# Optimization experiments

Measured on AMD Instinct MI355X. Metric: run time of the kernel, lower is better.

## Reference

```python
"""Two layers of a hybrid parallel-head-group backbone for a diffusion / flow-matching generator.

Inputs:
  x      (BATCH, SEQ, D_MODEL)      noisy latent tokens on a flattened grid (row = t // GRID_W, col = t % GRID_W)
  c      (BATCH, D_MODEL)           per-sample conditioning vector (timestep + pooled condition)
  ctx    (BATCH, CTX_LEN, D_MODEL)  context tokens, an un-noised prefix processed by the same layer weights
  c_ctx  (D_MODEL,)                 learned constant conditioning vector for context tokens
  plus per-layer parameters stacked on a leading DEPTH axis.
Output:
  (BATCH, SEQ, D_MODEL) latent stream after DEPTH layers.

Each layer: macaron half-step SwiGLU FFN -> parallel head-group token mixing
(Conformer conv | FNet 2-D Fourier | 2-D neighbourhood attention | banded sliding-window GQA with sink)
-> macaron half-step SwiGLU FFN. Every sub-layer: RMSNorm -> adaLN shift/scale -> f -> RMSNorm -> adaLN gate -> residual.
"""
import jax, jax.numpy as jnp
from jax import lax
import numpy as np

D_MODEL = 1024
BATCH = 16
SEQ = 2048
DEPTH = 2

CTX_LEN = 256
GRID_W = 64
MIX_WIDTH = D_MODEL
GROUP_W = MIX_WIDTH // 4
HEAD_DIM = 64
CONV_CH = GROUP_W
CONV_K = 31
FNET_GROUPS = GROUP_W // HEAD_DIM
NAT_HEADS = GROUP_W // HEAD_DIM
NAT_MAX_ROWS = 8
NAT_COLS = 16
NAT_QC = 16
NAT_KC = NAT_QC + NAT_COLS
SWA_Q_HEADS = GROUP_W // HEAD_DIM
SWA_KV_HEADS = 2
SWA_WINDOW = 128
SWA_BLOCK = 128
ROPE_BASE = 10000.0
FFN_DIM = 2816
MACARON_W = 0.5
N_MOD = 9
EPS = 1e-6
NEG = -1e30
IN_WIDTHS = (2 * CONV_CH, GROUP_W,
             NAT_HEADS * HEAD_DIM, NAT_HEADS * HEAD_DIM, NAT_HEADS * HEAD_DIM,
             SWA_Q_HEADS * HEAD_DIM, SWA_KV_HEADS * HEAD_DIM, SWA_KV_HEADS * HEAD_DIM)
IN_DIM = sum(IN_WIDTHS)
IN_SPLITS = tuple(int(v) for v in np.cumsum(IN_WIDTHS)[:-1])


def rms_norm(x, g):
    x32 = x.astype(jnp.float32)
    y = x32 * lax.rsqrt(jnp.mean(x32 * x32, axis=-1, keepdims=True) + EPS)
    return (y * g.astype(jnp.float32)).astype(x.dtype)


def modulate(x, shift, scale):
    return x * (1 + scale) + shift


def ffn_sublayer(x, shift, scale, gate, g_pre, g_post, w1, w3, w2):
    h = modulate(rms_norm(x, g_pre), shift, scale)
    y = (jax.nn.silu(h @ w1) * (h @ w3)) @ w2
    return x + MACARON_W * gate * rms_norm(y, g_post)


def split_heads(t, nh):
    return t.reshape(t.shape[0], t.shape[1], nh, t.shape[-1] // nh)


def conformer_conv(u, w, b, ln_g, ln_b):
    a = u[..., :CONV_CH] * jax.nn.sigmoid(u[..., CONV_CH:])
    y = lax.conv_general_dilated(a, w[:, None, :], window_strides=(1,),
                                 padding=[(CONV_K // 2, CONV_K // 2)],
                                 dimension_numbers=('NWC', 'WIO', 'NWC'),
                                 feature_group_count=CONV_CH) + b
    y32 = y.astype(jnp.float32)
    mu = jnp.mean(y32, axis=-1, keepdims=True)
    var = jnp.mean(jnp.square(y32 - mu), axis=-1, keepdims=True)
    yn = (y32 - mu) * lax.rsqrt(var + EPS) * ln_g.astype(jnp.float32) + ln_b.astype(jnp.float32)
    return jax.nn.silu(yn).astype(u.dtype)


def fourier_mix(u):
    b, n, _ = u.shape
    z = u.astype(jnp.float32).reshape(b, n, FNET_GROUPS, -1)
    y = jnp.fft.fft2(z, axes=(1, 3), norm='ortho').real
    return y.reshape(b, n, -1).astype(u.dtype)


def rope_1d(x, pos):
    half = x.shape[-1] // 2
    inv = ROPE_BASE ** (-jnp.arange(half, dtype=jnp.float32) / half)
    ang = pos[:, None] * inv[None, :]
    cos = jnp.cos(ang)[:, None, :]
    sin = jnp.sin(ang)[:, None, :]
    x1, x2 = x[..., :half], x[..., half:]
    return jnp.concatenate([x1 * cos - x2 * sin, x1 * sin + x2 * cos], axis=-1)


def axial_rope(x, rows, cols):
    x32 = x.astype(jnp.float32)
    h = x.shape[-1] // 2
    return jnp.concatenate([rope_1d(x32[..., :h], rows), rope_1d(x32[..., h:], cols)], axis=-1).astype(x.dtype)


def nat_geometry(rows):
    wr = min(NAT_MAX_ROWS, rows)
    ncb = GRID_W // NAT_QC
    r = np.arange(rows)
    rs = np.clip(r - wr // 2, 0, rows - wr)
    kr = rs[:, None] + np.arange(wr)[None, :]
    cb = np.clip(np.arange(ncb) * NAT_QC - NAT_COLS // 2, 0, GRID_W - NAT_KC)
    kc = cb[:, None] + np.arange(NAT_KC)[None, :]
    qc = np.arange(ncb)[:, None] * NAT_QC + np.arange(NAT_QC)[None, :]
    ws = np.clip(qc - NAT_COLS // 2, 0, GRID_W - NAT_COLS)
    col_ok = (kc[:, None, :] >= ws[..., None]) & (kc[:, None, :] < ws[..., None] + NAT_COLS)
    idx = kr[:, None, :, None] * GRID_W + kc[None, :, None, :]
    dr = kr - r[:, None] + NAT_MAX_ROWS - 1
    dc = np.clip(kc[:, None, :] - qc[..., None] + NAT_COLS - 1, 0, 2 * NAT_COLS - 2)
    return wr, idx, col_ok, dr, dc


def nat_attention(q, k, v, kx, vx, rel_bias):
    b, n, h, d = q.shape
    rows = n // GRID_W
    ncb = GRID_W // NAT_QC
    wr, idx, col_ok, dr, dc = nat_geometry(rows)
    nj = wr * NAT_KC
    qb = q.reshape(b, rows, ncb, NAT_QC, h, d)
    flat = jnp.asarray(idx.reshape(-1))
    kb = jnp.take(k, flat, axis=1).reshape(b, rows, ncb, nj, h, d)
    vb = jnp.take(v, flat, axis=1).reshape(b, rows, ncb, nj, h, d)
    bias = rel_bias.astype(jnp.float32)[:, dr[:, None, None, :, None], dc[None, :, :, None, :]]
    bias = jnp.where(col_ok[None, None, :, :, None, :], bias, NEG)
    bias = bias.reshape(h, rows, ncb, NAT_QC, nj).transpose(1, 2, 0, 3, 4)
    scale = d ** -0.5
    s_loc = jnp.einsum('brcqhd,brcjhd->brchqj', qb, kb).astype(jnp.float32) * scale + bias
    s_ctx = jnp.einsum('brcqhd,blhd->brchql', qb, kx).astype(jnp.float32) * scale
    p = jax.nn.softmax(jnp.concatenate([s_loc, s_ctx], axis=-1), axis=-1).astype(v.dtype)
    o = (jnp.einsum('brchqj,brcjhd->brcqhd', p[..., :nj], vb)
         + jnp.einsum('brchql,blhd->brcqhd', p[..., nj:], vx))
    return o.reshape(b, n, h * d)


def band_attention(q, k, v, kx, vx, sink):
    b, n, hq, d = q.shape
    hkv = k.shape[2]
    g = hq // hkv
    nb = n // SWA_BLOCK
    nl = kx.shape[1]
    qb = q.reshape(b, nb, SWA_BLOCK, hkv, g, d)

    def band(t):
        tp = jnp.pad(t, ((0, 0), (SWA_BLOCK, SWA_BLOCK), (0, 0), (0, 0))).reshape(b, nb + 2, SWA_BLOCK, hkv, d)
        return jnp.concatenate([tp[:, :-2], tp[:, 1:-1], tp[:, 2:]], axis=2)

    kb, vb = band(k), band(v)
    nj = 3 * SWA_BLOCK
    rel = np.arange(nj)[None, :] - SWA_BLOCK - np.arange(SWA_BLOCK)[:, None]
    kpos = (np.arange(nb)[:, None] - 1) * SWA_BLOCK + np.arange(nj)[None, :]
    ok = (np.abs(rel) <= SWA_WINDOW)[None] & ((kpos >= 0) & (kpos < n))[:, None, :]
    scale = d ** -0.5
    s_loc = jnp.einsum('bnqkgd,bnjkd->bnkgqj', qb, kb).astype(jnp.float32) * scale
    s_loc = jnp.where(ok[None, :, None, None], s_loc, NEG)
    s_ctx = jnp.einsum('bnqkgd,blkd->bnkgql', qb, kx).astype(jnp.float32) * scale
    s_sink = jnp.broadcast_to(sink.astype(jnp.float32).reshape(hkv, g)[None, None, :, :, None, None],
                              s_loc.shape[:-1] + (1,))
    p = jax.nn.softmax(jnp.concatenate([s_loc, s_ctx, s_sink], axis=-1), axis=-1).astype(v.dtype)
    o = (jnp.einsum('bnkgqj,bnjkd->bnqkgd', p[..., :nj], vb)
         + jnp.einsum('bnkgql,blkd->bnqkgd', p[..., nj:nj + nl], vx))
    return o.reshape(b, n, hq * d)


def dense_ctx_attention(q, k, v, sink):
    bsz, nl, nk, g, d = q.shape
    s = jnp.einsum('blkgd,bmkd->bkglm', q, k).astype(jnp.float32) * d ** -0.5
    if sink is None:
        p = jax.nn.softmax(s, axis=-1)
    else:
        s_sink = jnp.broadcast_to(sink.astype(jnp.float32).reshape(nk, g)[None, :, :, None, None], s.shape[:-1] + (1,))
        p = jax.nn.softmax(jnp.concatenate([s, s_sink], axis=-1), axis=-1)[..., :-1]
    o = jnp.einsum('bkglm,bmkd->blkgd', p.astype(v.dtype), v)
    return o.reshape(bsz, nl, nk * g * d)


def token_mix(h, hc, w_in, conv_w, conv_b, conv_ln_g, conv_ln_b, nat_bias, sinks, w_out, ctx_out):
    n = h.shape[1]
    t = jnp.arange(n, dtype=jnp.int32)
    rows = (t // GRID_W).astype(jnp.float32)
    cols = (t % GRID_W).astype(jnp.float32)
    ua, ub, qn, kn, vn, qs, ks, vs = jnp.split(h @ w_in, IN_SPLITS, axis=-1)
    xa, xb, cqn, ckn, cvn, cqs, cks, cvs = jnp.split(hc @ w_in, IN_SPLITS, axis=-1)
    ckn, cvn = split_heads(ckn, NAT_HEADS), split_heads(cvn, NAT_HEADS)
    cks, cvs = split_heads(cks, SWA_KV_HEADS), split_heads(cvs, SWA_KV_HEADS)
    y_a = conformer_conv(ua, conv_w, conv_b, conv_ln_g, conv_ln_b)
    y_b = fourier_mix(ub)
    y_c = nat_attention(split_heads(qn, NAT_HEADS), split_heads(kn, NAT_HEADS), split_heads(vn, NAT_HEADS),
                        ckn, cvn, nat_bias)
    y_d = band_attention(axial_rope(split_heads(qs, SWA_Q_HEADS), rows, cols),
                         axial_rope(split_heads(ks, SWA_KV_HEADS), rows, cols),
                         split_heads(vs, SWA_KV_HEADS), cks, cvs, sinks)
    y = jnp.concatenate([y_a, y_b, y_c, y_d], axis=-1) @ w_out
    if not ctx_out:
        return y, None
    bsz, nl = hc.shape[0], hc.shape[1]
    yc_a = conformer_conv(xa, conv_w, conv_b, conv_ln_g, conv_ln_b)
    yc_b = fourier_mix(xb)
    yc_c = dense_ctx_attention(cqn.reshape(bsz, nl, NAT_HEADS, 1, HEAD_DIM), ckn, cvn, None)
    yc_d = dense_ctx_attention(cqs.reshape(bsz, nl, SWA_KV_HEADS, SWA_Q_HEADS // SWA_KV_HEADS, HEAD_DIM),
                               cks, cvs, sinks)
    yc = jnp.concatenate([yc_a, yc_b, yc_c, yc_d], axis=-1) @ w_out
    return y, yc


def setup_inputs(seed: int = 0) -> dict:
    key = jax.random.key(seed)
    ks = jax.random.split(key, 20)
    nrm = jax.random.normal
    f32 = jnp.float32
    d = D_MODEL
    return {
        'x': nrm(ks[0], (BATCH, SEQ, d), f32),
        'c': nrm(ks[1], (BATCH, d), f32),
        'ctx': nrm(ks[2], (BATCH, CTX_LEN, d), f32),
        'c_ctx': nrm(ks[3], (d,), f32),
        'w_ada': nrm(ks[4], (DEPTH, d, N_MOD * d), f32) * (0.5 * d ** -0.5),
        'b_ada': nrm(ks[5], (DEPTH, N_MOD * d), f32) * 0.01,
        'norm_g': 1.0 + 0.05 * nrm(ks[6], (DEPTH, 6, d), f32),
        'ffn_w1': nrm(ks[7], (DEPTH, 2, d, FFN_DIM), f32) * d ** -0.5,
        'ffn_w3': nrm(ks[8], (DEPTH, 2, d, FFN_DIM), f32) * d ** -0.5,
        'ffn_w2': nrm(ks[9], (DEPTH, 2, FFN_DIM, d), f32) * FFN_DIM ** -0.5,
        'w_in': nrm(ks[10], (DEPTH, d, IN_DIM), f32) * d ** -0.5,
        'conv_w': nrm(ks[11], (DEPTH, CONV_K, CONV_CH), f32) * CONV_K ** -0.5,
        'conv_b': nrm(ks[12], (DEPTH, CONV_CH), f32) * 0.02,
        'conv_ln_g': 1.0 + 0.05 * nrm(ks[13], (DEPTH, CONV_CH), f32),
        'conv_ln_b': nrm(ks[14], (DEPTH, CONV_CH), f32) * 0.02,
        'nat_rel_bias': nrm(ks[15], (DEPTH, NAT_HEADS, 2 * NAT_MAX_ROWS - 1, 2 * NAT_COLS - 1), f32) * 0.2,
        'sink_logits': nrm(ks[16], (DEPTH, SWA_Q_HEADS), f32) * 0.5,
        'w_out': nrm(ks[17], (DEPTH, MIX_WIDTH, d), f32) * MIX_WIDTH ** -0.5,
    }


def reference(x, c, ctx, c_ctx, w_ada, b_ada, norm_g, ffn_w1, ffn_w3, ffn_w2, w_in, conv_w, conv_b,
              conv_ln_g, conv_ln_b, nat_rel_bias, sink_logits, w_out):
    bsz, d = x.shape[0], x.shape[-1]
    xl, xc = x, ctx
    sc = jax.nn.silu(c)
    scc = jax.nn.silu(c_ctx)
    for l in range(DEPTH):
        last = l == DEPTH - 1
        mod_l = (sc @ w_ada[l] + b_ada[l]).reshape(bsz, 1, N_MOD, d)
        mod_c = (scc @ w_ada[l] + b_ada[l]).reshape(N_MOD, d)
        xl = ffn_sublayer(xl, mod_l[..., 0, :], mod_l[..., 1, :], mod_l[..., 2, :], norm_g[l, 0], norm_g[l, 1],
                          ffn_w1[l, 0], ffn_w3[l, 0], ffn_w2[l, 0])
        xc = ffn_sublayer(xc, mod_c[0], mod_c[1], mod_c[2], norm_g[l, 0], norm_g[l, 1],
                          ffn_w1[l, 0], ffn_w3[l, 0], ffn_w2[l, 0])
        hl = modulate(rms_norm(xl, norm_g[l, 2]), mod_l[..., 3, :], mod_l[..., 4, :])
        hc = modulate(rms_norm(xc, norm_g[l, 2]), mod_c[3], mod_c[4])
        yl, yc = token_mix(hl, hc, w_in[l], conv_w[l], conv_b[l], conv_ln_g[l], conv_ln_b[l],
                           nat_rel_bias[l], sink_logits[l], w_out[l], not last)
        xl = xl + mod_l[..., 5, :] * rms_norm(yl, norm_g[l, 3])
        xl = ffn_sublayer(xl, mod_l[..., 6, :], mod_l[..., 7, :], mod_l[..., 8, :], norm_g[l, 4], norm_g[l, 5],
                          ffn_w1[l, 1], ffn_w3[l, 1], ffn_w2[l, 1])
        if not last:
            xc = xc + mod_c[5] * rms_norm(yc, norm_g[l, 3])
            xc = ffn_sublayer(xc, mod_c[6], mod_c[7], mod_c[8], norm_g[l, 4], norm_g[l, 5],
                              ffn_w1[l, 1], ffn_w3[l, 1], ffn_w2[l, 1])
    return xl
```

## Files before the change

### kernel.hip

```cpp
#include <hip/hip_runtime.h>
#include <hip/hip_cooperative_groups.h>
#include <cstdio>
#include <cstdint>
namespace cg = cooperative_groups;
namespace pg8 {
#define PG8_LAS __attribute__((address_space(3)))
typedef unsigned short bf16_t;
typedef short bf16x8 __attribute__((ext_vector_type(8)));
typedef float f32x4 __attribute__((ext_vector_type(4)));
typedef unsigned u32x4 __attribute__((ext_vector_type(4)));
constexpr int BM = 256, BK = 64, HALF = 128, HTB = HALF * BK * 2  , STAGE_BYTES = 8 * HTB, NXCD = 8, WGM = 8;

__host__ __device__ __forceinline__ int lds_byte(int r, int c) { const int st = (r >> 4) * 2 + (c >> 5), rr = r & 15, cc = c & 31, ob = rr * 64 + cc * 2; return st * 1024 + (ob ^ (((ob >> 9) & 1) << 5)); }
__host__ __device__ __forceinline__ void stage_rc(int b, int& R, int& C) { const int st = b / 1024, sb = b % 1024, swz = sb ^ (((sb >> 9) & 1) << 5); R = (st >> 1) * 16 + swz / 64; C = (st & 1) * 32 + (swz % 64) / 2; }
__host__ __device__ __forceinline__ int perm32(int rho) { const int n = rho >> 4, i = rho & 15; return 8 * (i >> 2) + 4 * n + (i & 3); }

struct Unit { int pm, pn; };
struct Gemm { const bf16_t* A; const bf16_t* Bt; int M, N, K; };

struct StaticOrder {
    int nM, nN, nwg, G, c;
    __host__ __device__ void init(int M, int N, int G_, int c_) { nM = M / BM; nN = N / BM; nwg = nM * nN; G = G_; c = c_; }
    __host__ __device__ bool next(int i, Unit& u) const {
        const long L = (long)i * G + c; if (L >= nwg) return false;
        int wgid = (int)L; { const int q = nwg / NXCD, r = nwg % NXCD, xcd = wgid % NXCD, off = wgid / NXCD; wgid = (xcd < r ? xcd * (q + 1) : r * (q + 1) + (xcd - r) * q) + off; }
        const int nig = WGM * nN, gid = wgid / nig, fm = gid * WGM, gsz = (nM - fm) < WGM ? (nM - fm) : WGM;
        u.pm = fm + ((wgid % nig) % gsz); u.pn = (wgid % nig) / gsz; return true;
    }
    __device__ __forceinline__ void a_ready(const Unit&) const {}
    __device__ __forceinline__ void done(const Unit&) const {}
};
__device__ __forceinline__ unsigned cvt_pk_bf16(float lo, float hi) { unsigned r; asm volatile("v_cvt_pk_bf16_f32 %0, %1, %2" : "=v"(r) : "v"(lo), "v"(hi)); return r; }
typedef float f32x2 __attribute__((ext_vector_type(2)));
template <class Epi, class Sched, bool ALIGN_EPI = false, bool SP2 = false>
__device__ __forceinline__ void gemm_phase(PG8_LAS unsigned char* lds, const Gemm g, const Sched& S, const Epi& E) {
    int tid_ = threadIdx.x; asm volatile("" : "+v"(tid_));
    const int tid = tid_, wid = __builtin_amdgcn_readfirstlane(tid >> 6), lane = tid & 63, wr = wid >> 2, wc = wid & 3, fr = lane & 15, fq = lane >> 4;
    const int K = g.K, nt = K / BK;
    unsigned voffA[2], voffB[2];
#pragma unroll
    for (int i = 0; i < 2; ++i) { int R, C; stage_rc(tid * 16 + i * 8192, R, C); const int Rb = Epi::PERM ? ((R & ~31) + perm32(R & 31)) : R;
        voffA[i] = (unsigned)(R * K + C) * 2u; voffB[i] = (unsigned)(Rb * K + C) * 2u; }
    const size_t kstep = (size_t)(BK * 2);
    const size_t hstep = (size_t)HALF * K * 2;
    const size_t tstep = 2 * hstep;
    const unsigned ldsw = (unsigned)wid * 1024u;
    const int aoff = lds_byte(wr * 64 + fr, fq * 8), boff = lds_byte(wc * 32 + fr, fq * 8);
#define PG8_SA(b, h) (((b) * 2 + (h)) * HTB)
#define PG8_SB(b, h) ((4 + (b) * 2 + (h)) * HTB)
#define PG8_STAGE(bufoff, gbase, voff) do { _Pragma("unroll") for (int _i = 0; _i < 2; ++_i) \
        __builtin_amdgcn_global_load_lds((const unsigned*)((const char*)(gbase) + (voff)[_i]), (PG8_LAS unsigned*)(lds + (bufoff) + ldsw + _i * 8192), 16, 0, 0); } while (0)
#define PG8_LDA(dst, b, h) do { _Pragma("unroll") for (int m = 0; m < 4; ++m) _Pragma("unroll") for (int k = 0; k < 2; ++k) dst[m][k] = *(const PG8_LAS bf16x8*)(lds + PG8_SA(b, h) + aoff + m * 2048 + k * 1024); } while (0)
#define PG8_LDB(dst, b, h) do { _Pragma("unroll") for (int n = 0; n < 2; ++n) _Pragma("unroll") for (int k = 0; k < 2; ++k) dst[n][k] = *(const PG8_LAS bf16x8*)(lds + PG8_SB(b, h) + boff + n * 2048 + k * 1024); } while (0)
#define PG8_MMA(ai, bj, At, Bt) do { __builtin_amdgcn_s_setprio(1); _Pragma("unroll") for (int m = 0; m < 4; ++m) _Pragma("unroll") for (int n = 0; n < 2; ++n) _Pragma("unroll") for (int k = 0; k < 2; ++k) \
        acc[ai][bj][m][n] = __builtin_amdgcn_mfma_f32_16x16x32_bf16(Bt[n][k], At[m][k], acc[ai][bj][m][n], 0, 0, 0); __builtin_amdgcn_s_setprio(0); } while (0)
#define PG8_WAIT_V(n) asm volatile("s_waitcnt vmcnt(" #n ")" ::: "memory")
#define PG8_WAIT_L(n) asm volatile("s_waitcnt lgkmcnt(" #n ")" ::: "memory")
#define PG8_BAR __builtin_amdgcn_s_barrier()
#define PG8_SCHED __builtin_amdgcn_sched_barrier(0)
    Unit cur, nxt; int ui = 0;
    if (!S.next(0, cur)) return;
    f32x4 acc[2][2][4][2];
#pragma unroll
    for (int a = 0; a < 2; ++a)
#pragma unroll
        for (int b = 0; b < 2; ++b)
#pragma unroll
            for (int m = 0; m < 4; ++m)
#pragma unroll
                for (int n = 0; n < 2; ++n) acc[a][b][m][n] = (f32x4){0.f, 0.f, 0.f, 0.f};
    bf16x8 At[4][2], B0[2][2], B1[2][2];
    const char* cA = (const char*)g.A + (size_t)cur.pm * tstep; const char* cB = (const char*)g.Bt + (size_t)cur.pn * tstep;
    S.a_ready(cur);
    if constexpr (SP2) {
        PG8_STAGE(PG8_SB(0, 0), cB, voffB); PG8_STAGE(PG8_SB(0, 1), cB + hstep, voffB); PG8_STAGE(PG8_SA(0, 0), cA, voffA); PG8_STAGE(PG8_SA(0, 1), cA + hstep, voffA);
        if (wr == 1) PG8_BAR;
        PG8_WAIT_V(2); PG8_BAR;
        PG8_STAGE(PG8_SB(1, 0), cB + kstep, voffB); PG8_STAGE(PG8_SA(1, 0), cA + kstep, voffA); PG8_STAGE(PG8_SB(1, 1), cB + hstep + kstep, voffB);
        PG8_WAIT_V(6); PG8_BAR;
    } else {
        PG8_STAGE(PG8_SB(0, 0), cB, voffB); PG8_STAGE(PG8_SA(0, 0), cA, voffA); PG8_STAGE(PG8_SB(0, 1), cB + hstep, voffB); PG8_STAGE(PG8_SA(0, 1), cA + hstep, voffA);
        if (wr == 1) PG8_BAR;
        PG8_WAIT_V(4); PG8_BAR;
        PG8_STAGE(PG8_SB(1, 0), cB + kstep, voffB); PG8_STAGE(PG8_SA(1, 0), cA + kstep, voffA); PG8_STAGE(PG8_SB(1, 1), cB + hstep + kstep, voffB);
        PG8_WAIT_V(6); PG8_BAR;
    }
    for (;;) {
        const bool has_next = S.next(ui + 1, nxt);
        const char* nA = has_next ? (const char*)g.A + (size_t)nxt.pm * tstep : cA; const char* nB = has_next ? (const char*)g.Bt + (size_t)nxt.pn * tstep : cB;
        for (int t = 0; t < nt; t += 2) {
            const bool last = (t == nt - 2);
            const char* a1 = cA + (size_t)(t + 1) * kstep;
            const char* a2 = last ? nA : cA + (size_t)(t + 2) * kstep; const char* b2 = last ? nB : cB + (size_t)(t + 2) * kstep;
            const char* a3 = a2 + kstep; const char* b3 = b2 + kstep;
            if (last && has_next) S.a_ready(nxt);
            if constexpr (SP2) {
            PG8_LDB(B0, 0, 0); PG8_LDB(B1, 0, 1); PG8_SCHED; PG8_LDA(At, 0, 0); PG8_STAGE(PG8_SA(1, 1), a1 + hstep, voffA);
            PG8_WAIT_V(8); PG8_WAIT_L(0); PG8_BAR; PG8_MMA(0, 0, At, B0); PG8_MMA(0, 1, At, B1); PG8_BAR; PG8_SCHED;
            PG8_LDA(At, 0, 1); PG8_STAGE(PG8_SB(0, 0), b2, voffB); PG8_STAGE(PG8_SB(0, 1), b2 + hstep, voffB); PG8_STAGE(PG8_SA(0, 0), a2, voffA);
            PG8_WAIT_V(8); PG8_WAIT_L(0); PG8_BAR; PG8_MMA(1, 0, At, B0); PG8_MMA(1, 1, At, B1); PG8_BAR; PG8_SCHED;
            PG8_LDB(B0, 1, 0); PG8_LDB(B1, 1, 1); PG8_SCHED; PG8_LDA(At, 1, 0); PG8_STAGE(PG8_SA(0, 1), a2 + hstep, voffA);
            PG8_WAIT_V(8); PG8_WAIT_L(0); PG8_BAR; PG8_MMA(0, 0, At, B0); PG8_MMA(0, 1, At, B1); PG8_BAR; PG8_SCHED;
            PG8_LDA(At, 1, 1); PG8_STAGE(PG8_SB(1, 0), b3, voffB); PG8_STAGE(PG8_SB(1, 1), b3 + hstep, voffB); PG8_STAGE(PG8_SA(1, 0), a3, voffA);
            PG8_WAIT_V(8); PG8_WAIT_L(0); PG8_BAR; PG8_MMA(1, 0, At, B0); PG8_MMA(1, 1, At, B1); PG8_BAR; PG8_SCHED;
            } else {
            PG8_LDB(B0, 0, 0); PG8_SCHED; PG8_LDA(At, 0, 0); PG8_STAGE(PG8_SA(1, 1), a1 + hstep, voffA);
            PG8_WAIT_L(8); PG8_BAR; PG8_WAIT_L(0); PG8_MMA(0, 0, At, B0); PG8_BAR; PG8_SCHED;
            PG8_LDB(B1, 0, 1); PG8_STAGE(PG8_SB(0, 0), b2, voffB);
            PG8_BAR; PG8_WAIT_L(0); PG8_MMA(0, 1, At, B1); PG8_BAR;
            PG8_LDA(At, 0, 1); PG8_STAGE(PG8_SA(0, 0), a2, voffA);
            PG8_BAR; PG8_WAIT_L(0); PG8_MMA(1, 0, At, B0); PG8_BAR; PG8_SCHED;
            PG8_STAGE(PG8_SB(0, 1), b2 + hstep, voffB);
            PG8_WAIT_V(6); PG8_BAR; PG8_MMA(1, 1, At, B1); PG8_BAR;
            PG8_LDB(B0, 1, 0); PG8_SCHED; PG8_LDA(At, 1, 0); PG8_STAGE(PG8_SA(0, 1), a2 + hstep, voffA);
            PG8_WAIT_L(8); PG8_BAR; PG8_WAIT_L(0); PG8_MMA(0, 0, At, B0); PG8_BAR; PG8_SCHED;
            PG8_LDB(B1, 1, 1); PG8_STAGE(PG8_SB(1, 0), b3, voffB);
            PG8_BAR; PG8_WAIT_L(0); PG8_MMA(0, 1, At, B1); PG8_BAR;
            PG8_LDA(At, 1, 1); PG8_STAGE(PG8_SA(1, 0), a3, voffA);
            PG8_BAR; PG8_WAIT_L(0); PG8_MMA(1, 0, At, B0); PG8_BAR; PG8_SCHED;
            PG8_STAGE(PG8_SB(1, 1), b3 + hstep, voffB);
            PG8_WAIT_V(6); PG8_BAR; PG8_MMA(1, 1, At, B1); PG8_BAR;
            }
        }
        if constexpr (ALIGN_EPI) { if (wr == 0) PG8_BAR; }
        if constexpr (!Epi::AFTER_DRAIN) { E(acc, cur, wr, wc, fr, fq); S.done(cur); }
        if (!has_next) break;
#pragma unroll
        for (int a = 0; a < 2; ++a)
#pragma unroll
            for (int b = 0; b < 2; ++b)
#pragma unroll
                for (int m = 0; m < 4; ++m)
#pragma unroll
                    for (int n = 0; n < 2; ++n) acc[a][b][m][n] = (f32x4){0.f, 0.f, 0.f, 0.f};
        cur = nxt; cA = nA; cB = nB; ++ui;
        if constexpr (ALIGN_EPI) { if (wr == 1) PG8_BAR; }
    }
    PG8_WAIT_V(0);
    if constexpr (!ALIGN_EPI) { if (wr == 0) PG8_BAR; }
    PG8_BAR;
    if constexpr (Epi::AFTER_DRAIN) { E.fused(acc, cur, wr, wc, fr, fq, lds, wid, lane); S.done(cur); }
#undef PG8_SA
#undef PG8_SB
#undef PG8_STAGE
#undef PG8_LDA
#undef PG8_LDB
#undef PG8_MMA
#undef PG8_WAIT_V
#undef PG8_WAIT_L
#undef PG8_BAR
#undef PG8_SCHED
}
}

#define LAS __attribute__((address_space(3)))
typedef unsigned short bf16_t;
typedef float f32x4 __attribute__((ext_vector_type(4)));
typedef float f32x2 __attribute__((ext_vector_type(2)));
typedef unsigned u32x4 __attribute__((ext_vector_type(4)));
typedef unsigned u32x2 __attribute__((ext_vector_type(2)));
typedef short bf16x8 __attribute__((ext_vector_type(8)));
typedef short bf16x4 __attribute__((ext_vector_type(4)));

constexpr int TL = 32768, TC = 4096, TA = 36864, DM = 1024, FF = 2816, NP = 1792, NMODC = 9216;
constexpr int LDS_BYTES = 131072;
#ifndef MIXMASK
#define MIXMASK 7
#endif
constexpr float EPSV = 1e-6f;
constexpr float LOG2E = 1.4426950408889634f;

constexpr size_t WS_XC   = 0;
constexpr size_t WS_YH   = WS_XC + (size_t)TC * DM * 4;
constexpr size_t WS_R1   = WS_YH + (size_t)TA * DM * 2;
constexpr size_t WS_PROJ = WS_R1;
constexpr size_t WS_PQT  = WS_PROJ + (size_t)TA * NP * 2;
constexpr size_t WS_PQTC = WS_PQT + (size_t)4096 * 4096 * 2;
constexpr size_t WS_YCAT = WS_PQTC + (size_t)4096 * 512 * 2;
constexpr size_t WS_R1END= WS_YCAT + (size_t)TA * DM * 2;
constexpr size_t WS_W13  = WS_R1END;
constexpr size_t WS_W2T  = WS_W13 + (size_t)4 * 5632 * 1024 * 2;
constexpr size_t WS_WIN  = WS_W2T + (size_t)4 * 1024 * 2816 * 2;
constexpr size_t WS_WOUT = WS_WIN + (size_t)2 * 2304 * 1024 * 2;
constexpr size_t WS_DFT  = WS_WOUT + (size_t)2 * 1024 * 1024 * 2;
constexpr size_t WS_DFTC = WS_DFT + (size_t)2048 * 4096 * 2;
constexpr size_t WS_MOD  = WS_DFTC + (size_t)256 * 512 * 2;
constexpr size_t WS_ROPE = WS_MOD + (size_t)2 * 17 * NMODC * 4;
constexpr size_t WS_END  = WS_ROPE + 64 * 16 * 2 * 4;
static_assert((size_t)TA * FF * 2 <= WS_R1END - WS_R1, "U must fit in R1");

struct Params {
    const float *x, *c, *ctx, *c_ctx, *w_ada, *b_ada, *norm_g, *w1, *w3, *w2, *w_in, *conv_w, *conv_b, *ln_g, *ln_b, *nat_bias, *sink, *w_out;
    float* out; unsigned char* ws;
};
typedef const __attribute__((address_space(4))) Params CParams;

__device__ __forceinline__ unsigned pk2(float lo, float hi) { return pg8::cvt_pk_bf16(lo, hi); }
__device__ __forceinline__ float bflo(unsigned v) { return __uint_as_float(v << 16); }
__device__ __forceinline__ float bfhi(unsigned v) { return __uint_as_float(v & 0xffff0000u); }
__device__ __forceinline__ float wave_sum(float v) {
#pragma unroll
    for (int o = 1; o < 64; o <<= 1) v += __shfl_xor(v, o);
    return v;
}
__device__ __forceinline__ int otid() { int t = threadIdx.x; asm volatile("" : "+v"(t)); return t; }
__device__ __forceinline__ int obid() { int t = blockIdx.x; asm volatile("" : "+s"(t)); return t; }
__device__ __forceinline__ float fast_exp2(float x) { return __builtin_amdgcn_exp2f(x); }
__device__ __forceinline__ float fast_rcp(float x) { return __builtin_amdgcn_rcpf(x); }
__device__ __forceinline__ float silu_f(float v) { return v * fast_rcp(1.0f + fast_exp2(-v * LOG2E)); }
__device__ __forceinline__ float sigmoid_f(float v) { return fast_rcp(1.0f + fast_exp2(-v * LOG2E)); }

struct EpiSwiGLU {
    static constexpr bool PERM = true, AFTER_DRAIN = false;
    bf16_t* U;
    __device__ __forceinline__ void operator()(const f32x4 (&acc)[2][2][4][2], const pg8::Unit& u, int wr, int wc, int fr, int fq) const {
        const int row0 = u.pm * 256 + wr * 64 + fr, col0 = u.pn * 128 + wc * 32 + 8 * fq;
#pragma unroll
        for (int ai = 0; ai < 2; ++ai)
#pragma unroll
            for (int m = 0; m < 4; ++m) {
                bf16_t* rowp = U + (size_t)(row0 + ai * 128 + m * 16) * FF + col0;
                float v[8];
#pragma unroll
                for (int n = 0; n < 2; ++n)
#pragma unroll
                    for (int j = 0; j < 4; ++j) v[n * 4 + j] = silu_f(acc[ai][0][m][n][j]) * acc[ai][1][m][n][j];
                u32x4 w; w.x = pk2(v[0], v[1]); w.y = pk2(v[2], v[3]); w.z = pk2(v[4], v[5]); w.w = pk2(v[6], v[7]);
                *(u32x4*)rowp = w;
            }
    }
};
struct EpiBf16Tile {
    static constexpr bool PERM = true, AFTER_DRAIN = false;
    bf16_t* O; int ldc, row_pn, col_pn;
    __device__ __forceinline__ void operator()(const f32x4 (&acc)[2][2][4][2], const pg8::Unit& u, int wr, int wc, int fr, int fq) const {
        const int row0 = u.pm * 256 + u.pn * row_pn + wr * 64 + fr, col0 = u.pn * col_pn + wc * 32 + 8 * fq;
#pragma unroll
        for (int ai = 0; ai < 2; ++ai)
#pragma unroll
            for (int m = 0; m < 4; ++m) {
                bf16_t* rowp = O + (size_t)(row0 + ai * 128 + m * 16) * ldc + col0;
#pragma unroll
                for (int bj = 0; bj < 2; ++bj) {
                    const f32x4 v0 = acc[ai][bj][m][0], v1 = acc[ai][bj][m][1];
                    u32x4 w; w.x = pk2(v0[0], v0[1]); w.y = pk2(v0[2], v0[3]); w.z = pk2(v1[0], v1[1]); w.w = pk2(v1[2], v1[3]);
                    *(u32x4*)(rowp + bj * 128) = w;
                }
            }
    }
};
struct EpiPQ {
    static constexpr bool PERM = true, AFTER_DRAIN = false;
    bf16_t* PQT; bf16_t* PQTC;
    __device__ __forceinline__ void operator()(const f32x4 (&acc)[2][2][4][2], const pg8::Unit& u, int wr, int wc, int fr, int fq) const {
        const int cl = wc * 32 + 8 * fq;
#pragma unroll
        for (int ai = 0; ai < 2; ++ai)
#pragma unroll
            for (int m = 0; m < 4; ++m) {
                const int mp = u.pm * 256 + ai * 128 + wr * 64 + m * 16 + fr;
                const int g = mp >> 7, pq = (mp >> 6) & 1, cp = mp & 63;
                bf16_t* rowp;
                if (u.pn < 128) { const int b = u.pn >> 3, n0 = (u.pn & 7) * 256; rowp = PQT + (size_t)(b * 256 + g * 64 + cp) * 4096 + pq * 2048 + n0 + cl; }
                else { const int b = u.pn - 128; rowp = PQTC + (size_t)(b * 256 + g * 64 + cp) * 512 + pq * 256 + cl; }
#pragma unroll
                for (int bj = 0; bj < 2; ++bj) {
                    const f32x4 v0 = acc[ai][bj][m][0], v1 = acc[ai][bj][m][1];
                    u32x4 w; w.x = pk2(v0[0], v0[1]); w.y = pk2(v0[2], v0[3]); w.z = pk2(v1[0], v1[1]); w.w = pk2(v1[2], v1[3]);
                    *(u32x4*)(rowp + bj * 128) = w;
                }
            }
    }
};
struct EpiWin {
    static constexpr bool PERM = false, AFTER_DRAIN = false;
    bf16_t* P; const float* rope;
    __device__ __forceinline__ void operator()(const f32x4 (&acc)[2][2][4][2], const pg8::Unit& u, int wr, int wc, int fr, int fq) const {
        const int row0 = u.pm * 256 + wr * 64 + fr, col0 = u.pn * 256 + wc * 32 + 4 * fq;
        const float qs = (u.pn == 2 || u.pn == 5) ? 0.125f : 1.0f;
        const bool lat = u.pm < 128;
#pragma unroll
        for (int ai = 0; ai < 2; ++ai)
#pragma unroll
            for (int m = 0; m < 4; ++m) {
                const int r = row0 + ai * 128 + m * 16;
                bf16_t* rowp = P + (size_t)r * NP + col0;
                const int t = r & 2047;
                const int pos = (wc & 1) ? (t & 63) : (t >> 6);
#pragma unroll
                for (int bj = 0; bj < 2; ++bj) {
                    f32x4 v0 = acc[ai][bj][m][0], v1 = acc[ai][bj][m][1];
                    const bool dorope = lat && (u.pn == 5 || (u.pn == 6 && bj == 0));
                    if (dorope) {
                        const f32x4 cs0 = *(const f32x4*)(rope + (pos * 16 + 4 * fq) * 2), cs1 = *(const f32x4*)(rope + (pos * 16 + 4 * fq) * 2 + 4);
                        const float c0 = cs0[0], s0 = cs0[1], c1 = cs0[2], s1 = cs0[3], c2 = cs1[0], s2 = cs1[1], c3 = cs1[2], s3 = cs1[3];
                        f32x4 a, b;
                        a[0] = v0[0] * c0 - v1[0] * s0; b[0] = v0[0] * s0 + v1[0] * c0;
                        a[1] = v0[1] * c1 - v1[1] * s1; b[1] = v0[1] * s1 + v1[1] * c1;
                        a[2] = v0[2] * c2 - v1[2] * s2; b[2] = v0[2] * s2 + v1[2] * c2;
                        a[3] = v0[3] * c3 - v1[3] * s3; b[3] = v0[3] * s3 + v1[3] * c3;
                        v0 = a; v1 = b;
                    }
                    v0 = v0 * qs; v1 = v1 * qs;
                    u32x2 w0, w1; w0.x = pk2(v0[0], v0[1]); w0.y = pk2(v0[2], v0[3]); w1.x = pk2(v1[0], v1[1]); w1.y = pk2(v1[2], v1[3]);
                    *(u32x2*)(rowp + bj * 128) = w0; *(u32x2*)(rowp + bj * 128 + 16) = w1;
                }
            }
    }
};

__device__ __forceinline__ void transpose_tile(LAS unsigned char* lds, const float* src, int ld_src, int col0, int k0, bf16_t* dst, int ld_dst, int r0) {
    LAS float* t = (LAS float*)lds;
    const int tid = otid();
#pragma unroll
    for (int i = 0; i < 8; ++i) { const int kk = (tid >> 6) + 8 * i, cc = tid & 63; t[kk * 65 + cc] = src[(size_t)(k0 + kk) * ld_src + col0 + cc]; }
    __syncthreads();
    { const int r = tid >> 3, c8 = tid & 7; const LAS float* s = t + (8 * c8) * 65 + r;
      u32x4 o; o.x = pk2(s[0], s[65]); o.y = pk2(s[2 * 65], s[3 * 65]); o.z = pk2(s[4 * 65], s[5 * 65]); o.w = pk2(s[6 * 65], s[7 * 65]);
      *(u32x4*)(dst + (size_t)(r0 + r) * ld_dst + k0 + 8 * c8) = o; }
    __syncthreads();
}

__device__ __forceinline__ void phase0(CParams& p, LAS unsigned char* lds) {
    const int tid = otid(), wave = tid >> 6, lane = tid & 63;
    unsigned char* ws = p.ws;
    constexpr int N_MODS = 288, N_TR_L = 2 * 1408 + 2 * 704 + 448 + 256, N_TR = 2 * N_TR_L, N_FOLD = 256, N_DFT = 2048 + 256, N_ROPE = 1;
    constexpr int TOTAL = N_MODS + N_TR + N_FOLD + N_DFT + N_ROPE;
    bool mods_loaded = false;
    for (int it = obid(); it < TOTAL; it += gridDim.x) {
        int r = it;
        if (r < N_MODS) {
            LAS float* sS = (LAS float*)lds;
            LAS float* sR = sS + 17 * 1024;
            if (!mods_loaded) {
                for (int i = tid; i < 17 * 1024; i += 512) { const float v = (i < 16384) ? p.c[i] : p.c_ctx[i - 16384]; sS[i] = v / (1.0f + __expf(-v)); }
                __syncthreads(); mods_loaded = true;
            }
            const int l = r / 144, j0 = (r % 144) * 64, k0 = wave * 128;
            float acc[17];
#pragma unroll
            for (int q = 0; q < 17; ++q) acc[q] = 0.f;
            const float* wp = p.w_ada + ((size_t)l * 1024 + k0) * NMODC + j0 + lane;
#pragma unroll 4
            for (int kk = 0; kk < 128; ++kk) {
                const float wv = wp[(size_t)kk * NMODC];
#pragma unroll
                for (int q = 0; q < 17; ++q) acc[q] += sS[q * 1024 + k0 + kk] * wv;
            }
#pragma unroll
            for (int q = 0; q < 17; ++q) sR[(wave * 17 + q) * 64 + lane] = acc[q];
            __syncthreads();
            float* MOD = (float*)(ws + WS_MOD);
            for (int o = tid; o < 17 * 64; o += 512) {
                const int q = o >> 6, ln = o & 63; float s = p.b_ada[l * NMODC + j0 + ln];
#pragma unroll
                for (int w = 0; w < 8; ++w) s += sR[(w * 17 + q) * 64 + ln];
                MOD[(size_t)(l * 17 + q) * NMODC + j0 + ln] = s;
            }
            __syncthreads();
            continue;
        }
        r -= N_MODS;
        if (mods_loaded) { __syncthreads(); mods_loaded = false; }
        if (r < N_TR) {
            const int l = r / N_TR_L; int q = r % N_TR_L;
            if (q < 2 * 1408) { const int f = q / 1408; q %= 1408; const int rt = q / 16, kt = q % 16; const int R0 = rt * 64, tile = R0 >> 8, w = R0 & 255, bj = w >> 7, cc = w & 127;
                const float* src = (bj ? p.w3 : p.w1) + (size_t)(l * 2 + f) * 1024 * FF;
                transpose_tile(lds, src, FF, 128 * tile + cc, kt * 64, (bf16_t*)(ws + WS_W13) + (size_t)(l * 2 + f) * 5632 * 1024, 1024, R0); continue; }
            q -= 2 * 1408;
            if (q < 2 * 704) { const int f = q / 704; q %= 704; const int rt = q / 44, kt = q % 44;
                transpose_tile(lds, p.w2 + (size_t)(l * 2 + f) * FF * 1024, 1024, rt * 64, kt * 64, (bf16_t*)(ws + WS_W2T) + (size_t)(l * 2 + f) * 1024 * FF, FF, rt * 64); continue; }
            q -= 2 * 704;
            if (q < 448) { const int rt = q / 16, kt = q % 16; const int R0 = rt * 64; const int col0 = R0 < 512 ? R0 : R0 + 256;
                transpose_tile(lds, p.w_in + (size_t)l * 1024 * 2048, 2048, col0, kt * 64, (bf16_t*)(ws + WS_WIN) + (size_t)l * 2304 * 1024, 1024, R0); continue; }
            q -= 448;
            { const int rt = q / 16, kt = q % 16;
                transpose_tile(lds, p.w_out + (size_t)l * 1024 * 1024, 1024, rt * 64, kt * 64, (bf16_t*)(ws + WS_WOUT) + (size_t)l * 1024 * 1024, 1024, rt * 64); continue; }
        }
        r -= N_TR;
        if (r < N_FOLD) {
            const int l = r >> 7, k0 = (r & 127) * 8;
            LAS float* sW = (LAS float*)lds;
            LAS float* sC = sW + 2048;
            for (int i = tid; i < 2048; i += 512) { const int kk = i >> 8, cc = i & 255; sW[i] = p.w_in[((size_t)l * 1024 + k0 + kk) * 2048 + 512 + cc]; }
            if (tid < 64) sC[tid] = cospif((float)tid * (1.0f / 32.0f));
            __syncthreads();
            const int g = tid >> 7, j = tid & 127, jj = j & 63, isS = j >> 6;
            float acc[8];
#pragma unroll
            for (int q = 0; q < 8; ++q) acc[q] = 0.f;
            for (int c = 0; c < 64; ++c) {
                const int mm = (c * jj) & 63; const float tv = sC[isS ? ((mm - 16) & 63) : mm];
#pragma unroll
                for (int q = 0; q < 8; ++q) acc[q] += sW[q * 256 + g * 64 + c] * tv;
            }
            u32x4 o; o.x = pk2(acc[0] * 0.125f, acc[1] * 0.125f); o.y = pk2(acc[2] * 0.125f, acc[3] * 0.125f); o.z = pk2(acc[4] * 0.125f, acc[5] * 0.125f); o.w = pk2(acc[6] * 0.125f, acc[7] * 0.125f);
            *(u32x4*)((bf16_t*)(ws + WS_WIN) + ((size_t)l * 2304 + 1792 + g * 128 + j) * 1024 + k0) = o;
            __syncthreads();
            continue;
        }
        r -= N_FOLD;
        if (r < N_DFT) {
            if (r < 2048) { const int np = r; const float sc = 0.022097086912079608f;
                float v[8];
#pragma unroll
                for (int e = 0; e < 8; ++e) { const int k = tid * 8 + e, kk = k & 2047, mm = (np * kk) & 2047; const float a = (float)mm * (1.0f / 1024.0f);
                    v[e] = (k < 2048 ? cospif(a) : -sinpif(a)) * sc; }
                u32x4 o; o.x = pk2(v[0], v[1]); o.y = pk2(v[2], v[3]); o.z = pk2(v[4], v[5]); o.w = pk2(v[6], v[7]);
                *(u32x4*)((bf16_t*)(ws + WS_DFT) + (size_t)np * 4096 + tid * 8) = o;
            } else if (tid < 64) { const int np = r - 2048; const float sc = 0.0625f;
                float v[8];
#pragma unroll
                for (int e = 0; e < 8; ++e) { const int k = tid * 8 + e, kk = k & 255, mm = (np * kk) & 255; const float a = (float)mm * (1.0f / 128.0f);
                    v[e] = (k < 256 ? cospif(a) : -sinpif(a)) * sc; }
                u32x4 o; o.x = pk2(v[0], v[1]); o.y = pk2(v[2], v[3]); o.z = pk2(v[4], v[5]); o.w = pk2(v[6], v[7]);
                *(u32x4*)((bf16_t*)(ws + WS_DFTC) + (size_t)np * 512 + tid * 8) = o;
            }
            continue;
        }
        r -= N_DFT;
        {
            float* tab = (float*)(ws + WS_ROPE);
            for (int e = tid; e < 1024; e += 512) { const int pos = e >> 4, i = e & 15;
                const float inv = fast_exp2(-(float)i * (13.287712379549449f / 16.0f));
                const float tt = (float)pos * inv * 0.3183098861837907f;
                tab[2 * e] = cospif(tt); tab[2 * e + 1] = sinpif(tt); }
        }
    }
}

struct EwArgs {
    const float* xin_lat; const float* xin_ctx; float* xout_lat; float* xout_ctx;
    const bf16_t* Y; const float* gpost; float fac; const float* gate;
    bf16_t* H; const float* gpre; const float* shift; const float* scale;
    int nrows;
};
__device__ __forceinline__ void ew_pass(const float* xin_lat, const float* xin_ctx, float* xout_lat, float* xout_ctx, const bf16_t* Yp, const float* gpost, float fac, const float* gate,
                                        bf16_t* Hp, const float* gpre, const float* shift, const float* scale, int nrows) {
    EwArgs a; a.xin_lat = xin_lat; a.xin_ctx = xin_ctx; a.xout_lat = xout_lat; a.xout_ctx = xout_ctx; a.Y = Yp; a.gpost = gpost; a.fac = fac; a.gate = gate; a.H = Hp; a.gpre = gpre; a.shift = shift; a.scale = scale; a.nrows = nrows;
    const int tid = otid(); const int wave = tid >> 6, lane = tid & 63;
    for (int t = obid() * 8 + wave; t < a.nrows; t += gridDim.x * 8) {
        const bool lat = t < TL; const int b = lat ? (t >> 11) : 16;
        const float* xr = lat ? a.xin_lat + (size_t)t * DM : a.xin_ctx + (size_t)(t - TL) * DM;
        f32x4 x[4];
#pragma unroll
        for (int j = 0; j < 4; ++j) x[j] = *(const f32x4*)(xr + 4 * lane + 256 * j);
        if (a.Y) {
            f32x4 y[4]; float ss = 0.f;
#pragma unroll
            for (int j = 0; j < 4; ++j) { const u32x2 w = *(const u32x2*)(a.Y + (size_t)t * DM + 4 * lane + 256 * j);
                y[j][0] = bflo(w.x); y[j][1] = bfhi(w.x); y[j][2] = bflo(w.y); y[j][3] = bfhi(w.y);
                ss += (y[j][0] * y[j][0] + y[j][1] * y[j][1]) + (y[j][2] * y[j][2] + y[j][3] * y[j][3]); }
            const float rstd = 1.0f / sqrtf(wave_sum(ss) * (1.0f / DM) + EPSV);
#pragma unroll
            for (int j = 0; j < 4; ++j) { const f32x4 gt = *(const f32x4*)(a.gate + (size_t)b * NMODC + 4 * lane + 256 * j); const f32x4 gp = *(const f32x4*)(a.gpost + 4 * lane + 256 * j);
                x[j] = x[j] + (gt * a.fac) * (y[j] * rstd * gp); }
        }
        float* xo = lat ? (a.xout_lat ? a.xout_lat + (size_t)t * DM : nullptr) : (a.xout_ctx ? a.xout_ctx + (size_t)(t - TL) * DM : nullptr);
        if (xo) {
#pragma unroll
            for (int j = 0; j < 4; ++j) *(f32x4*)(xo + 4 * lane + 256 * j) = x[j];
        }
        if (a.H) {
            float ss = 0.f;
#pragma unroll
            for (int j = 0; j < 4; ++j) ss += (x[j][0] * x[j][0] + x[j][1] * x[j][1]) + (x[j][2] * x[j][2] + x[j][3] * x[j][3]);
            const float rstd = 1.0f / sqrtf(wave_sum(ss) * (1.0f / DM) + EPSV);
#pragma unroll
            for (int j = 0; j < 4; ++j) { const int cidx = 4 * lane + 256 * j;
                const f32x4 g = *(const f32x4*)(a.gpre + cidx), sh = *(const f32x4*)(a.shift + (size_t)b * NMODC + cidx), sc = *(const f32x4*)(a.scale + (size_t)b * NMODC + cidx);
                const f32x4 h = (x[j] * rstd * g) * (sc + 1.0f) + sh;
                u32x2 w; w.x = pk2(h[0], h[1]); w.y = pk2(h[2], h[3]);
                *(u32x2*)(a.H + (size_t)t * DM + cidx) = w; }
        }
    }
}

__device__ __forceinline__ void conv_item(CParams& p, LAS unsigned char* lds, int l, int s, int tb) {
    const int tid = otid(), wave = tid >> 6, lane = tid & 63;
    const bf16_t* PROJ = (const bf16_t*)(p.ws + WS_PROJ); bf16_t* YCAT = (bf16_t*)(p.ws + WS_YCAT);
    LAS float* sA = (LAS float*)lds;
    LAS float* sY = sA + 62 * 256;
    const int tokbase = s < 16 ? s * 2048 : TL + (s - 16) * 256, len = s < 16 ? 2048 : 256, t0 = tb * 32;
    for (int u = tid; u < 62 * 32; u += 512) {
        const int rr = u >> 5, c8 = (u & 31) * 8, tt = t0 - 15 + rr;
        float v[8];
        if (tt >= 0 && tt < len) {
            const bf16_t* rp = PROJ + (size_t)(tokbase + tt) * NP + c8;
            const u32x4 ua = *(const u32x4*)rp, ug = *(const u32x4*)(rp + 256);
            v[0] = bflo(ua.x) * sigmoid_f(bflo(ug.x)); v[1] = bfhi(ua.x) * sigmoid_f(bfhi(ug.x));
            v[2] = bflo(ua.y) * sigmoid_f(bflo(ug.y)); v[3] = bfhi(ua.y) * sigmoid_f(bfhi(ug.y));
            v[4] = bflo(ua.z) * sigmoid_f(bflo(ug.z)); v[5] = bfhi(ua.z) * sigmoid_f(bfhi(ug.z));
            v[6] = bflo(ua.w) * sigmoid_f(bflo(ug.w)); v[7] = bfhi(ua.w) * sigmoid_f(bfhi(ug.w));
        } else {
#pragma unroll
            for (int e = 0; e < 8; ++e) v[e] = 0.f;
        }
        *(LAS f32x4*)(sA + rr * 256 + c8) = (f32x4){v[0], v[1], v[2], v[3]};
        *(LAS f32x4*)(sA + rr * 256 + c8 + 4) = (f32x4){v[4], v[5], v[6], v[7]};
    }
    __syncthreads();
    {
        const int ch = tid & 255, half = tid >> 8;
        float w[31];
#pragma unroll
        for (int j = 0; j < 31; ++j) w[j] = p.conv_w[((size_t)l * 31 + j) * 256 + ch];
        const float bias = p.conv_b[l * 256 + ch];
#pragma unroll 4
        for (int tl = 0; tl < 16; ++tl) {
            const int tok = half * 16 + tl; float acc = bias;
#pragma unroll
            for (int j = 0; j < 31; ++j) acc += sA[(tok + j) * 256 + ch] * w[j];
            sY[tok * 256 + ch] = acc;
        }
    }
    __syncthreads();
    {
        const f32x4 lg = *(const f32x4*)(p.ln_g + l * 256 + 4 * lane), lb = *(const f32x4*)(p.ln_b + l * 256 + 4 * lane);
#pragma unroll
        for (int q = 0; q < 4; ++q) {
            const int tok = wave * 4 + q;
            const f32x4 v = *(const LAS f32x4*)(sY + tok * 256 + 4 * lane);
            const float mean = wave_sum((v[0] + v[1]) + (v[2] + v[3])) * (1.0f / 256.0f);
            const f32x4 d = v - mean;
            const float var = wave_sum((d[0] * d[0] + d[1] * d[1]) + (d[2] * d[2] + d[3] * d[3])) * (1.0f / 256.0f);
            const float rstd = 1.0f / sqrtf(var + EPSV);
            const f32x4 yn = d * rstd * lg + lb;
            u32x2 o; o.x = pk2(silu_f(yn[0]), silu_f(yn[1])); o.y = pk2(silu_f(yn[2]), silu_f(yn[3]));
            *(u32x2*)(YCAT + (size_t)(tokbase + t0 + tok) * DM + 4 * lane) = o;
        }
    }
    __syncthreads();
}

struct AttnItem {
    int mode;
    int qtok0;
    int qcol0, qcol1, ocol0, ocol1;
    int kcol0, kcol1, vcol0, vcol1; int nslots;
    int nloc, loctok0;
    int ctxtok0;
    int r, rs;
    int q0, kp0;
    int has_sink; float sink0, sink1;
    int h0;
};
constexpr int KROW = 72;
constexpr int VROW = 68;
constexpr int K_BYTES = 64 * KROW * 2, V_BYTES = 64 * VROW * 2;

__device__ __forceinline__ void attn_item(CParams& p, LAS unsigned char* lds, int l, const AttnItem& it) {
    const int tid = otid(), wave = tid >> 6, lane = tid & 63, g = wave >> 2, wq = wave & 3, fr = lane & 15, fq = lane >> 4;
    const bf16_t* PROJ = (const bf16_t*)(p.ws + WS_PROJ); bf16_t* YCAT = (bf16_t*)(p.ws + WS_YCAT);
    LAS unsigned char* sK = lds;
    LAS unsigned char* sV = lds + 2 * K_BYTES;
    LAS float* sB = (LAS float*)(lds + 2 * K_BYTES + 2 * V_BYTES);
    const int slot = it.nslots == 2 ? g : 0;
    if (it.mode == 0) { for (int i = tid; i < 2 * 465; i += 512) sB[i] = p.nat_bias[(size_t)(l * 4 + it.h0) * 465 + i]; }
    bf16x8 qf[2];
    { const bf16_t* qp = PROJ + (size_t)(it.qtok0 + wq * 16 + fr) * NP + (g ? it.qcol1 : it.qcol0) + 8 * fq;
      qf[0] = *(const bf16x8*)qp; qf[1] = *(const bf16x8*)(qp + 32); }
    float mrun = -3.0e38f, lsum = 0.f;
    f32x4 o[4];
#pragma unroll
    for (int db = 0; db < 4; ++db) o[db] = (f32x4){0.f, 0.f, 0.f, 0.f};
    const int nchunks = 4 + it.nloc;
    const int srow = tid >> 3, sseg = tid & 7;
    u32x4 kreg[2], vreg[2];
    auto chunk_tok = [&](int c) { return c < 4 ? it.ctxtok0 + 64 * c : it.loctok0 + 64 * (c - 4); };
    auto gload = [&](int c) {
        const bf16_t* rp = PROJ + (size_t)(chunk_tok(c) + srow) * NP + 8 * sseg;
#pragma unroll
        for (int s = 0; s < 2; ++s) if (s < it.nslots) { kreg[s] = *(const u32x4*)(rp + (s ? it.kcol1 : it.kcol0)); vreg[s] = *(const u32x4*)(rp + (s ? it.vcol1 : it.vcol0)); }
    };
    gload(0);
    for (int c = 0; c < nchunks; ++c) {
        __syncthreads();
#pragma unroll
        for (int s = 0; s < 2; ++s) if (s < it.nslots) {
            *(LAS u32x4*)(sK + s * K_BYTES + (srow * KROW + 8 * sseg) * 2) = kreg[s];
            LAS bf16_t* vt = (LAS bf16_t*)(sV + s * V_BYTES) + (8 * sseg) * VROW + srow;
            vt[0 * VROW] = (bf16_t)(vreg[s].x & 0xffffu); vt[1 * VROW] = (bf16_t)(vreg[s].x >> 16);
            vt[2 * VROW] = (bf16_t)(vreg[s].y & 0xffffu); vt[3 * VROW] = (bf16_t)(vreg[s].y >> 16);
            vt[4 * VROW] = (bf16_t)(vreg[s].z & 0xffffu); vt[5 * VROW] = (bf16_t)(vreg[s].z >> 16);
            vt[6 * VROW] = (bf16_t)(vreg[s].w & 0xffffu); vt[7 * VROW] = (bf16_t)(vreg[s].w >> 16);
        }
        __syncthreads();
        if (c + 1 < nchunks) gload(c + 1);
        f32x4 sacc[4];
        const LAS unsigned char* kb_base = sK + slot * K_BYTES + (fr * KROW + 8 * fq) * 2;
#pragma unroll
        for (int kb = 0; kb < 4; ++kb) {
            sacc[kb] = (f32x4){0.f, 0.f, 0.f, 0.f};
#pragma unroll
            for (int kk = 0; kk < 2; ++kk) {
                const bf16x8 a = *(const LAS bf16x8*)(kb_base + (16 * kb * KROW + 32 * kk) * 2);
                sacc[kb] = __builtin_amdgcn_mfma_f32_16x16x32_bf16(a, qf[kk], sacc[kb], 0, 0, 0);
            }
        }
        const int qi = wq * 16 + fr;
        if (c >= 4 && it.mode == 0) {
            const int wsx = min(max(qi - 8, 0), 48);
            const int dr = (it.rs + (c - 4)) - it.r + 7;
            const LAS float* bt = sB + g * 465 + dr * 31;
#pragma unroll
            for (int kb = 0; kb < 4; ++kb)
#pragma unroll
                for (int j = 0; j < 4; ++j) { const int kc = 16 * kb + 4 * fq + j; const bool ok = (kc >= wsx) && (kc < wsx + 16);
                    const int dc = min(max(kc - qi + 15, 0), 30);
                    sacc[kb][j] = ok ? (sacc[kb][j] + bt[dc]) * LOG2E : -1.0e30f; }
        } else if (c >= 4 && it.mode == 1) {
            const int qpos = it.q0 + qi, kbase = it.kp0 + 64 * (c - 4);
#pragma unroll
            for (int kb = 0; kb < 4; ++kb)
#pragma unroll
                for (int j = 0; j < 4; ++j) { const int kpos = kbase + 16 * kb + 4 * fq + j; const int d = kpos - qpos; const bool ok = (d <= 128) && (d >= -128);
                    sacc[kb][j] = ok ? sacc[kb][j] * LOG2E : -1.0e30f; }
        } else {
#pragma unroll
            for (int kb = 0; kb < 4; ++kb) sacc[kb] = sacc[kb] * LOG2E;
        }
        float cm = sacc[0][0];
#pragma unroll
        for (int kb = 0; kb < 4; ++kb)
#pragma unroll
            for (int j = 0; j < 4; ++j) cm = fmaxf(cm, sacc[kb][j]);
        cm = fmaxf(cm, __shfl_xor(cm, 16)); cm = fmaxf(cm, __shfl_xor(cm, 32));
        const float mnew = fmaxf(mrun, cm), alpha = fast_exp2(mrun - mnew);
        mrun = mnew;
        float ps = 0.f;
#pragma unroll
        for (int kb = 0; kb < 4; ++kb)
#pragma unroll
            for (int j = 0; j < 4; ++j) { sacc[kb][j] = fast_exp2(sacc[kb][j] - mnew); ps += sacc[kb][j]; }
        lsum = lsum * alpha + ps;
#pragma unroll
        for (int db = 0; db < 4; ++db) o[db] = o[db] * alpha;
        const LAS unsigned char* vb_base = sV + slot * V_BYTES + (fr * VROW + 4 * fq) * 2;
#pragma unroll
        for (int grp = 0; grp < 2; ++grp) {
            union { bf16x8 v; unsigned u[4]; } pb;
            pb.u[0] = pk2(sacc[2 * grp][0], sacc[2 * grp][1]); pb.u[1] = pk2(sacc[2 * grp][2], sacc[2 * grp][3]);
            pb.u[2] = pk2(sacc[2 * grp + 1][0], sacc[2 * grp + 1][1]); pb.u[3] = pk2(sacc[2 * grp + 1][2], sacc[2 * grp + 1][3]);
#pragma unroll
            for (int db = 0; db < 4; ++db) {
                union { bf16x8 v; u32x2 h[2]; } av;
                av.h[0] = *(const LAS u32x2*)(vb_base + (16 * db * VROW + 32 * grp) * 2);
                av.h[1] = *(const LAS u32x2*)(vb_base + (16 * db * VROW + 32 * grp + 16) * 2);
                o[db] = __builtin_amdgcn_mfma_f32_16x16x32_bf16(av.v, pb.v, o[db], 0, 0, 0);
            }
        }
    }
    lsum += __shfl_xor(lsum, 16); lsum += __shfl_xor(lsum, 32);
    if (it.has_sink) lsum += fast_exp2((g ? it.sink1 : it.sink0) * LOG2E - mrun);
    const float inv = 1.0f / lsum;
    bf16_t* op = YCAT + (size_t)(it.qtok0 + wq * 16 + fr) * DM + (g ? it.ocol1 : it.ocol0) + 4 * fq;
#pragma unroll
    for (int db = 0; db < 4; ++db) { u32x2 w; w.x = pk2(o[db][0] * inv, o[db][1] * inv); w.y = pk2(o[db][2] * inv, o[db][3] * inv); *(u32x2*)(op + 16 * db) = w; }
    __syncthreads();
}

constexpr int C_UA = 0, C_QN = 512, C_KN = 768, C_VN = 1024, C_QS = 1280, C_KS = 1536, C_VS = 1664;

__device__ __forceinline__ void mix_items(CParams& p, LAS unsigned char* lds, int l) {
    const int n_attn = (l == 0) ? 2304 : 2048;
    const int n_conv = (l == 0) ? 1024 + 128 : 1024;
    const int start = (obid() + 128) % gridDim.x;
    for (int i = start; i < n_attn + n_conv; i += gridDim.x) {
        if (i >= n_attn) {
            if constexpr ((MIXMASK & 4) == 0) continue;
            const int ci = i - n_attn;
            if (ci < 1024) conv_item(p, lds, l, ci >> 6, ci & 63);
            else { const int cj = ci - 1024; conv_item(p, lds, l, 16 + (cj >> 3), cj & 7); }
            continue;
        }
        AttnItem it{};
        if (i < 1024) {
            const int b = i >> 6, r = (i >> 1) & 31, hp = i & 1;
            it.mode = 0; it.qtok0 = b * 2048 + r * 64; it.nslots = 2; it.h0 = 2 * hp;
            { const int h = 2 * hp; it.qcol0 = C_QN + 64 * h; it.kcol0 = C_KN + 64 * h; it.vcol0 = C_VN + 64 * h; it.ocol0 = 512 + 64 * h;
              it.qcol1 = it.qcol0 + 64; it.kcol1 = it.kcol0 + 64; it.vcol1 = it.vcol0 + 64; it.ocol1 = it.ocol0 + 64; }
            it.r = r; it.rs = min(max(r - 4, 0), 24); it.nloc = 8; it.loctok0 = b * 2048 + it.rs * 64; it.ctxtok0 = TL + b * 256;
        } else if (i < 2048) {
            const int k = i - 1024, b = k >> 6, qb = (k >> 1) & 31, kvh = k & 1;
            it.mode = 1; it.qtok0 = b * 2048 + qb * 64; it.nslots = 1;
            { const int h = 2 * kvh; it.qcol0 = C_QS + 64 * h; it.ocol0 = 768 + 64 * h; it.sink0 = p.sink[l * 4 + h]; it.sink1 = p.sink[l * 4 + h + 1];
              it.qcol1 = it.qcol0 + 64; it.ocol1 = it.ocol0 + 64; it.kcol0 = it.kcol1 = C_KS + 64 * kvh; it.vcol0 = it.vcol1 = C_VS + 64 * kvh; }
            it.has_sink = 1; it.q0 = qb * 64;
            const int ks = max(qb * 64 - 128, 0), ke = min(qb * 64 + 192, 2048);
            it.kp0 = ks; it.nloc = (ke - ks) >> 6; it.loctok0 = b * 2048 + ks; it.ctxtok0 = TL + b * 256;
        } else if (i < 2176) {
            const int k = i - 2048, b = k >> 3, qb = (k >> 1) & 3, hp = k & 1;
            it.mode = 2; it.qtok0 = TL + b * 256 + qb * 64; it.nslots = 2;
            { const int h = 2 * hp; it.qcol0 = C_QN + 64 * h; it.kcol0 = C_KN + 64 * h; it.vcol0 = C_VN + 64 * h; it.ocol0 = 512 + 64 * h;
              it.qcol1 = it.qcol0 + 64; it.kcol1 = it.kcol0 + 64; it.vcol1 = it.vcol0 + 64; it.ocol1 = it.ocol0 + 64; }
            it.nloc = 0; it.ctxtok0 = TL + b * 256;
        } else {
            const int k = i - 2176, b = k >> 3, qb = (k >> 1) & 3, kvh = k & 1;
            it.mode = 2; it.qtok0 = TL + b * 256 + qb * 64; it.nslots = 1;
            { const int h = 2 * kvh; it.qcol0 = C_QS + 64 * h; it.ocol0 = 768 + 64 * h; it.sink0 = p.sink[l * 4 + h]; it.sink1 = p.sink[l * 4 + h + 1];
              it.qcol1 = it.qcol0 + 64; it.ocol1 = it.ocol0 + 64; it.kcol0 = it.kcol1 = C_KS + 64 * kvh; it.vcol0 = it.vcol1 = C_VS + 64 * kvh; }
            it.has_sink = 1; it.nloc = 0; it.ctxtok0 = TL + b * 256;
        }
        if constexpr ((MIXMASK & 2) != 0) attn_item(p, lds, l, it);
    }
}

constexpr int N_PHASES = 22;
#ifndef PHMASK
#define PHMASK 0xff
#endif

__device__ __forceinline__ void run_phase(CParams& p, LAS unsigned char* lds, int ph) {
    unsigned char* ws = p.ws;
    bf16_t* YH = (bf16_t*)(ws + WS_YH); bf16_t* U = (bf16_t*)(ws + WS_R1); bf16_t* PROJ = (bf16_t*)(ws + WS_PROJ); bf16_t* YCAT = (bf16_t*)(ws + WS_YCAT);
    float* XC = (float*)(ws + WS_XC); const float* MOD = (const float*)(ws + WS_MOD);
    const int G = gridDim.x, c = obid();
    if (ph == 0) { if constexpr ((PHMASK & 1) != 0) phase0(p, lds); return; }
    if (ph == 1) {
        if constexpr ((PHMASK & 2) == 0) return;
        ew_pass(p.x, p.ctx, p.out, XC, nullptr, nullptr, 0.f, nullptr, YH, p.norm_g, MOD, MOD + 1024, TA); return;
    }
    const int l = (ph - 2) / 10, k = (ph - 2) % 10;
    const float* MODL = MOD + (size_t)l * 17 * NMODC; const float* NG = p.norm_g + (size_t)l * 6 * DM;
    const int rows_late = (l == 0) ? TA : TL;
    switch (k) {
    case 0: case 7: {
        if constexpr ((PHMASK & 4) == 0) break;
        const int f = (k == 7), M = f ? rows_late : TA;
        pg8::Gemm g{YH, (const bf16_t*)(ws + WS_W13) + (size_t)(l * 2 + f) * 5632 * 1024, M, 5632, 1024};
        pg8::StaticOrder S; S.init(M, 5632, G, c); EpiSwiGLU E{U};
        pg8::gemm_phase<EpiSwiGLU, pg8::StaticOrder, true, true>(lds, g, S, E);
    } break;
    case 1: case 8: case 5: {
        if constexpr ((PHMASK & 8) == 0) break;
        const bool isout = (k == 5); const int f = (k == 8), M = (k == 1) ? TA : rows_late;
        pg8::Gemm g{isout ? YCAT : U, isout ? (const bf16_t*)(ws + WS_WOUT) + (size_t)l * 1024 * 1024 : (const bf16_t*)(ws + WS_W2T) + (size_t)(l * 2 + f) * 1024 * FF, M, 1024, isout ? 1024 : FF};
        pg8::StaticOrder S; S.init(M, 1024, G, c); EpiBf16Tile E{YH, 1024, 0, 256};
        pg8::gemm_phase<EpiBf16Tile, pg8::StaticOrder, true, true>(lds, g, S, E);
    } break;
    case 2: case 6: case 9: {
        if constexpr ((PHMASK & 2) == 0) break;
        const int gi = (k == 2) ? 2 : (k == 6 ? 5 : 8), ni = (k == 2) ? 1 : (k == 6 ? 3 : 5);
        const int nrows = (k == 2) ? TA : rows_late;
        const bool lastl = (k == 9 && l == 1);
        const float* gpre = (k == 2) ? NG + 2 * DM : (k == 6 ? NG + 4 * DM : p.norm_g + 6 * DM);
        const float* shift = (k == 2) ? MODL + 3 * 1024 : (k == 6 ? MODL + 6 * 1024 : MOD + 17 * NMODC);
        const float* scale = (k == 2) ? MODL + 4 * 1024 : (k == 6 ? MODL + 7 * 1024 : MOD + 17 * NMODC + 1024);
        float* outp = p.out;
        ew_pass(outp, XC, outp, XC, YH, NG + ni * DM, (k == 6) ? 1.0f : 0.5f, MODL + gi * 1024, lastl ? nullptr : YH, gpre, shift, scale, nrows);
    } break;
    case 3: {
        if constexpr ((PHMASK & 16) == 0) break;
        const bf16_t* W = (const bf16_t*)(ws + WS_WIN) + (size_t)l * 2304 * 1024;
        { pg8::Gemm g{YH, W, TA, NP, 1024}; pg8::StaticOrder S; S.init(TA, NP, G, c); EpiWin E{PROJ, (const float*)(ws + WS_ROPE)};
          pg8::gemm_phase<EpiWin, pg8::StaticOrder, true, true>(lds, g, S, E); }
        { const int N = (l == 0) ? TA : TL; pg8::Gemm g{W + (size_t)1792 * 1024, YH, 512, N, 1024}; pg8::StaticOrder S; S.init(512, N, G, (c + 16) % G);
          EpiPQ E{(bf16_t*)(ws + WS_PQT), (bf16_t*)(ws + WS_PQTC)};
          pg8::gemm_phase<EpiPQ, pg8::StaticOrder, true, true>(lds, g, S, E); }
    } break;
    case 4: {
        if constexpr ((PHMASK & 32) == 0) break;
        if constexpr ((MIXMASK & 1) != 0)
        for (int v = 0; v < ((l == 0) ? 2 : 1); ++v) {
            pg8::Gemm g = v == 0 ? pg8::Gemm{(const bf16_t*)(ws + WS_DFT), (const bf16_t*)(ws + WS_PQT), 2048, 4096, 4096}
                                 : pg8::Gemm{(const bf16_t*)(ws + WS_DFTC), (const bf16_t*)(ws + WS_PQTC), 256, 4096, 512};
            pg8::StaticOrder S; S.init(g.M, g.N, G, v == 0 ? c : (c + G - 128) % G);
            EpiBf16Tile E = v == 0 ? EpiBf16Tile{YCAT + 256, 1024, 2048, 0} : EpiBf16Tile{YCAT + (size_t)TL * DM + 256, 1024, 256, 0};
            pg8::gemm_phase<EpiBf16Tile, pg8::StaticOrder, true, true>(lds, g, S, E);
        }
        if constexpr ((MIXMASK & 6) != 0) mix_items(p, lds, l);
    } break;
    }
}

__global__ void __launch_bounds__(512, 2) mega(Params p, int ph0, int ph1) {
    extern __shared__ __attribute__((aligned(16))) unsigned char lds_raw[];
    LAS unsigned char* lds = (LAS unsigned char*)lds_raw;
    cg::grid_group grid = cg::this_grid();
    for (int ph = ph0; ph < ph1; ++ph) {
        CParams* q = (CParams*)__builtin_amdgcn_kernarg_segment_ptr(); asm volatile("" : "+s"(q));
        run_phase(*q, lds, ph);
        if (ph + 1 < ph1) grid.sync();
    }
}

#ifndef ONE_LAUNCH
#define ONE_LAUNCH 1
#endif

extern "C" void kernel_launch(void* const* d_in, const int* in_sizes, int n_in, void* d_out, int out_size, void* d_ws, size_t ws_size, hipStream_t stream) {
    static int grid = 0;
    if (grid == 0) {
        if (ws_size < WS_END) { fprintf(stderr, "kernel_launch: workspace too small: %zu < %zu\n", ws_size, (size_t)WS_END); grid = -1; return; }
        int dev = 0, cus = 0, per_cu = 0;
        hipGetDevice(&dev); hipDeviceGetAttribute(&cus, hipDeviceAttributeMultiprocessorCount, dev);
        hipFuncSetAttribute((const void*)mega, hipFuncAttributeMaxDynamicSharedMemorySize, LDS_BYTES);
        hipOccupancyMaxActiveBlocksPerMultiprocessor(&per_cu, (const void*)mega, 512, LDS_BYTES);
        if (per_cu < 1) { fprintf(stderr, "kernel_launch: occupancy query says %d blocks per CU\n", per_cu); per_cu = 1; }
        (void)hipGetLastError();
        grid = cus;
    }
    if (grid < 0) return;
    Params p{};
    p.x = (const float*)d_in[0]; p.c = (const float*)d_in[1]; p.ctx = (const float*)d_in[2]; p.c_ctx = (const float*)d_in[3];
    p.w_ada = (const float*)d_in[4]; p.b_ada = (const float*)d_in[5]; p.norm_g = (const float*)d_in[6];
    p.w1 = (const float*)d_in[7]; p.w3 = (const float*)d_in[8]; p.w2 = (const float*)d_in[9]; p.w_in = (const float*)d_in[10];
    p.conv_w = (const float*)d_in[11]; p.conv_b = (const float*)d_in[12]; p.ln_g = (const float*)d_in[13]; p.ln_b = (const float*)d_in[14];
    p.nat_bias = (const float*)d_in[15]; p.sink = (const float*)d_in[16]; p.w_out = (const float*)d_in[17];
    p.out = (float*)d_out; p.ws = (unsigned char*)d_ws;
#if ONE_LAUNCH
    int ph0 = 0, ph1 = N_PHASES;
    void* args[] = {&p, &ph0, &ph1};
    hipError_t e = hipLaunchCooperativeKernel((const void*)mega, dim3(grid), dim3(512), args, LDS_BYTES, stream);
    if (e != hipSuccess) fprintf(stderr, "cooperative launch failed: %s (grid %d)\n", hipGetErrorString(e), grid);
#else
    for (int ph = 0; ph < N_PHASES; ++ph) {
        int ph0 = ph, ph1 = ph + 1;
        void* args[] = {&p, &ph0, &ph1};
        hipError_t e = hipLaunchCooperativeKernel((const void*)mega, dim3(grid), dim3(512), args, LDS_BYTES, stream);
        if (e != hipSuccess) { fprintf(stderr, "launch %d failed: %s (grid %d)\n", ph, hipGetErrorString(e), grid); break; }
    }
#endif
}
```

Measured before the change: 4.606 ms.

## Replace grid.sync with hierarchical XCD barrier, pad workspace strides, split DFT GEMMs

Swaps the cooperative-groups grid sync between phases for a custom two-level barrier: blocks first arrive on a per-XCD counter, then one block per XCD arrives on a top-level counter, with a spin cap and timeout fallback. Adds separate lda/ldb leading dimensions to the GEMM so YCAT, DFT and PQT buffers can use padded strides, which should reduce channel or bank conflicts. Splits the Fourier GEMMs into half-K pieces and restructures phase0 weight transposes and the first elementwise pass. The cost is added complexity, a memset per launch, and a risk of hangs or races in the hand-written barrier.

Result: faster. 4.315 ms (-6.3%).

```diff
diff --git a/kernel.hip b/kernel.hip
--- a/kernel.hip
+++ b/kernel.hip
@@ -16,7 +16,7 @@
 __host__ __device__ __forceinline__ int perm32(int rho) { const int n = rho >> 4, i = rho & 15; return 8 * (i >> 2) + 4 * n + (i & 3); }
 
 struct Unit { int pm, pn; };
-struct Gemm { const bf16_t* A; const bf16_t* Bt; int M, N, K; };
+struct Gemm { const bf16_t* A; const bf16_t* Bt; int M, N, K, lda, ldb; };
 
 struct StaticOrder {
     int nM, nN, nwg, G, c;
@@ -40,10 +40,10 @@
     unsigned voffA[2], voffB[2];
 #pragma unroll
     for (int i = 0; i < 2; ++i) { int R, C; stage_rc(tid * 16 + i * 8192, R, C); const int Rb = Epi::PERM ? ((R & ~31) + perm32(R & 31)) : R;
-        voffA[i] = (unsigned)(R * K + C) * 2u; voffB[i] = (unsigned)(Rb * K + C) * 2u; }
+        voffA[i] = (unsigned)(R * g.lda + C) * 2u; voffB[i] = (unsigned)(Rb * g.ldb + C) * 2u; }
     const size_t kstep = (size_t)(BK * 2);
-    const size_t hstep = (size_t)HALF * K * 2;
-    const size_t tstep = 2 * hstep;
+    const size_t hstepA = (size_t)HALF * g.lda * 2, hstepB = (size_t)HALF * g.ldb * 2;
+    const size_t tstepA = 2 * hstepA, tstepB = 2 * hstepB;
     const unsigned ldsw = (unsigned)wid * 1024u;
     const int aoff = lds_byte(wr * 64 + fr, fq * 8), boff = lds_byte(wc * 32 + fr, fq * 8);
 #define PG8_SA(b, h) (((b) * 2 + (h)) * HTB)
@@ -70,24 +70,24 @@
 #pragma unroll
                 for (int n = 0; n < 2; ++n) acc[a][b][m][n] = (f32x4){0.f, 0.f, 0.f, 0.f};
     bf16x8 At[4][2], B0[2][2], B1[2][2];
-    const char* cA = (const char*)g.A + (size_t)cur.pm * tstep; const char* cB = (const char*)g.Bt + (size_t)cur.pn * tstep;
+    const char* cA = (const char*)g.A + (size_t)cur.pm * tstepA; const char* cB = (const char*)g.Bt + (size_t)cur.pn * tstepB;
     S.a_ready(cur);
     if constexpr (SP2) {
-        PG8_STAGE(PG8_SB(0, 0), cB, voffB); PG8_STAGE(PG8_SB(0, 1), cB + hstep, voffB); PG8_STAGE(PG8_SA(0, 0), cA, voffA); PG8_STAGE(PG8_SA(0, 1), cA + hstep, voffA);
+        PG8_STAGE(PG8_SB(0, 0), cB, voffB); PG8_STAGE(PG8_SB(0, 1), cB + hstepB, voffB); PG8_STAGE(PG8_SA(0, 0), cA, voffA); PG8_STAGE(PG8_SA(0, 1), cA + hstepA, voffA);
         if (wr == 1) PG8_BAR;
         PG8_WAIT_V(2); PG8_BAR;
-        PG8_STAGE(PG8_SB(1, 0), cB + kstep, voffB); PG8_STAGE(PG8_SA(1, 0), cA + kstep, voffA); PG8_STAGE(PG8_SB(1, 1), cB + hstep + kstep, voffB);
+        PG8_STAGE(PG8_SB(1, 0), cB + kstep, voffB); PG8_STAGE(PG8_SA(1, 0), cA + kstep, voffA); PG8_STAGE(PG8_SB(1, 1), cB + hstepB + kstep, voffB);
         PG8_WAIT_V(6); PG8_BAR;
     } else {
-        PG8_STAGE(PG8_SB(0, 0), cB, voffB); PG8_STAGE(PG8_SA(0, 0), cA, voffA); PG8_STAGE(PG8_SB(0, 1), cB + hstep, voffB); PG8_STAGE(PG8_SA(0, 1), cA + hstep, voffA);
+        PG8_STAGE(PG8_SB(0, 0), cB, voffB); PG8_STAGE(PG8_SA(0, 0), cA, voffA); PG8_STAGE(PG8_SB(0, 1), cB + hstepB, voffB); PG8_STAGE(PG8_SA(0, 1), cA + hstepA, voffA);
         if (wr == 1) PG8_BAR;
         PG8_WAIT_V(4); PG8_BAR;
-        PG8_STAGE(PG8_SB(1, 0), cB + kstep, voffB); PG8_STAGE(PG8_SA(1, 0), cA + kstep, voffA); PG8_STAGE(PG8_SB(1, 1), cB + hstep + kstep, voffB);
+        PG8_STAGE(PG8_SB(1, 0), cB + kstep, voffB); PG8_STAGE(PG8_SA(1, 0), cA + kstep, voffA); PG8_STAGE(PG8_SB(1, 1), cB + hstepB + kstep, voffB);
         PG8_WAIT_V(6); PG8_BAR;
     }
     for (;;) {
         const bool has_next = S.next(ui + 1, nxt);
-        const char* nA = has_next ? (const char*)g.A + (size_t)nxt.pm * tstep : cA; const char* nB = has_next ? (const char*)g.Bt + (size_t)nxt.pn * tstep : cB;
+        const char* nA = has_next ? (const char*)g.A + (size_t)nxt.pm * tstepA : cA; const char* nB = has_next ? (const char*)g.Bt + (size_t)nxt.pn * tstepB : cB;
         for (int t = 0; t < nt; t += 2) {
             const bool last = (t == nt - 2);
             const char* a1 = cA + (size_t)(t + 1) * kstep;
@@ -95,30 +95,30 @@
             const char* a3 = a2 + kstep; const char* b3 = b2 + kstep;
             if (last && has_next) S.a_ready(nxt);
             if constexpr (SP2) {
-            PG8_LDB(B0, 0, 0); PG8_LDB(B1, 0, 1); PG8_SCHED; PG8_LDA(At, 0, 0); PG8_STAGE(PG8_SA(1, 1), a1 + hstep, voffA);
+            PG8_LDB(B0, 0, 0); PG8_LDB(B1, 0, 1); PG8_SCHED; PG8_LDA(At, 0, 0); PG8_STAGE(PG8_SA(1, 1), a1 + hstepA, voffA);
             PG8_WAIT_V(8); PG8_WAIT_L(0); PG8_BAR; PG8_MMA(0, 0, At, B0); PG8_MMA(0, 1, At, B1); PG8_BAR; PG8_SCHED;
-            PG8_LDA(At, 0, 1); PG8_STAGE(PG8_SB(0, 0), b2, voffB); PG8_STAGE(PG8_SB(0, 1), b2 + hstep, voffB); PG8_STAGE(PG8_SA(0, 0), a2, voffA);
+            PG8_LDA(At, 0, 1); PG8_STAGE(PG8_SB(0, 0), b2, voffB); PG8_STAGE(PG8_SB(0, 1), b2 + hstepB, voffB); PG8_STAGE(PG8_SA(0, 0), a2, voffA);
             PG8_WAIT_V(8); PG8_WAIT_L(0); PG8_BAR; PG8_MMA(1, 0, At, B0); PG8_MMA(1, 1, At, B1); PG8_BAR; PG8_SCHED;
-            PG8_LDB(B0, 1, 0); PG8_LDB(B1, 1, 1); PG8_SCHED; PG8_LDA(At, 1, 0); PG8_STAGE(PG8_SA(0, 1), a2 + hstep, voffA);
+            PG8_LDB(B0, 1, 0); PG8_LDB(B1, 1, 1); PG8_SCHED; PG8_LDA(At, 1, 0); PG8_STAGE(PG8_SA(0, 1), a2 + hstepA, voffA);
             PG8_WAIT_V(8); PG8_WAIT_L(0); PG8_BAR; PG8_MMA(0, 0, At, B0); PG8_MMA(0, 1, At, B1); PG8_BAR; PG8_SCHED;
-            PG8_LDA(At, 1, 1); PG8_STAGE(PG8_SB(1, 0), b3, voffB); PG8_STAGE(PG8_SB(1, 1), b3 + hstep, voffB); PG8_STAGE(PG8_SA(1, 0), a3, voffA);
+            PG8_LDA(At, 1, 1); PG8_STAGE(PG8_SB(1, 0), b3, voffB); PG8_STAGE(PG8_SB(1, 1), b3 + hstepB, voffB); PG8_STAGE(PG8_SA(1, 0), a3, voffA);
             PG8_WAIT_V(8); PG8_WAIT_L(0); PG8_BAR; PG8_MMA(1, 0, At, B0); PG8_MMA(1, 1, At, B1); PG8_BAR; PG8_SCHED;
             } else {
-            PG8_LDB(B0, 0, 0); PG8_SCHED; PG8_LDA(At, 0, 0); PG8_STAGE(PG8_SA(1, 1), a1 + hstep, voffA);
+            PG8_LDB(B0, 0, 0); PG8_SCHED; PG8_LDA(At, 0, 0); PG8_STAGE(PG8_SA(1, 1), a1 + hstepA, voffA);
             PG8_WAIT_L(8); PG8_BAR; PG8_WAIT_L(0); PG8_MMA(0, 0, At, B0); PG8_BAR; PG8_SCHED;
             PG8_LDB(B1, 0, 1); PG8_STAGE(PG8_SB(0, 0), b2, voffB);
             PG8_BAR; PG8_WAIT_L(0); PG8_MMA(0, 1, At, B1); PG8_BAR;
             PG8_LDA(At, 0, 1); PG8_STAGE(PG8_SA(0, 0), a2, voffA);
             PG8_BAR; PG8_WAIT_L(0); PG8_MMA(1, 0, At, B0); PG8_BAR; PG8_SCHED;
-            PG8_STAGE(PG8_SB(0, 1), b2 + hstep, voffB);
+            PG8_STAGE(PG8_SB(0, 1), b2 + hstepB, voffB);
             PG8_WAIT_V(6); PG8_BAR; PG8_MMA(1, 1, At, B1); PG8_BAR;
-            PG8_LDB(B0, 1, 0); PG8_SCHED; PG8_LDA(At, 1, 0); PG8_STAGE(PG8_SA(0, 1), a2 + hstep, voffA);
+            PG8_LDB(B0, 1, 0); PG8_SCHED; PG8_LDA(At, 1, 0); PG8_STAGE(PG8_SA(0, 1), a2 + hstepA, voffA);
             PG8_WAIT_L(8); PG8_BAR; PG8_WAIT_L(0); PG8_MMA(0, 0, At, B0); PG8_BAR; PG8_SCHED;
             PG8_LDB(B1, 1, 1); PG8_STAGE(PG8_SB(1, 0), b3, voffB);
             PG8_BAR; PG8_WAIT_L(0); PG8_MMA(0, 1, At, B1); PG8_BAR;
             PG8_LDA(At, 1, 1); PG8_STAGE(PG8_SA(1, 0), a3, voffA);
             PG8_BAR; PG8_WAIT_L(0); PG8_MMA(1, 0, At, B0); PG8_BAR; PG8_SCHED;
-            PG8_STAGE(PG8_SB(1, 1), b3 + hstep, voffB);
+            PG8_STAGE(PG8_SB(1, 1), b3 + hstepB, voffB);
             PG8_WAIT_V(6); PG8_BAR; PG8_MMA(1, 1, At, B1); PG8_BAR;
             }
         }
@@ -163,7 +163,8 @@
 typedef short bf16x4 __attribute__((ext_vector_type(4)));
 
 constexpr int TL = 32768, TC = 4096, TA = 36864, DM = 1024, FF = 2816, NP = 1792, NMODC = 9216;
-constexpr int LDS_BYTES = 131072;
+constexpr int YC_LD = 1280, DFT_LD = 4160, PQT_LD = 4160, DFTC_LD = 576, PQTC_LD = 576;
+constexpr int LDS_BYTES = 131072 + 16;
 #ifndef MIXMASK
 #define MIXMASK 7
 #endif
@@ -175,18 +176,19 @@
 constexpr size_t WS_R1   = WS_YH + (size_t)TA * DM * 2;
 constexpr size_t WS_PROJ = WS_R1;
 constexpr size_t WS_PQT  = WS_PROJ + (size_t)TA * NP * 2;
-constexpr size_t WS_PQTC = WS_PQT + (size_t)4096 * 4096 * 2;
-constexpr size_t WS_YCAT = WS_PQTC + (size_t)4096 * 512 * 2;
-constexpr size_t WS_R1END= WS_YCAT + (size_t)TA * DM * 2;
+constexpr size_t WS_PQTC = WS_PQT + (size_t)4096 * PQT_LD * 2;
+constexpr size_t WS_YCAT = WS_PQTC + (size_t)4096 * PQTC_LD * 2;
+constexpr size_t WS_R1END= WS_YCAT + (size_t)TA * YC_LD * 2;
 constexpr size_t WS_W13  = WS_R1END;
 constexpr size_t WS_W2T  = WS_W13 + (size_t)4 * 5632 * 1024 * 2;
 constexpr size_t WS_WIN  = WS_W2T + (size_t)4 * 1024 * 2816 * 2;
 constexpr size_t WS_WOUT = WS_WIN + (size_t)2 * 2304 * 1024 * 2;
-constexpr size_t WS_DFT  = WS_WOUT + (size_t)2 * 1024 * 1024 * 2;
-constexpr size_t WS_DFTC = WS_DFT + (size_t)2048 * 4096 * 2;
-constexpr size_t WS_MOD  = WS_DFTC + (size_t)256 * 512 * 2;
+constexpr size_t WS_DFT  = WS_WOUT + (size_t)2 * 1024 * YC_LD * 2;
+constexpr size_t WS_DFTC = WS_DFT + (size_t)2048 * DFT_LD * 2;
+constexpr size_t WS_MOD  = WS_DFTC + (size_t)256 * DFTC_LD * 2;
 constexpr size_t WS_ROPE = WS_MOD + (size_t)2 * 17 * NMODC * 4;
-constexpr size_t WS_END  = WS_ROPE + 64 * 16 * 2 * 4;
+constexpr size_t WS_BAR  = WS_ROPE + 64 * 16 * 2 * 4;
+constexpr size_t WS_END  = WS_BAR + 3456 * 4;
 static_assert((size_t)TA * FF * 2 <= WS_R1END - WS_R1, "U must fit in R1");
 
 struct Params {
@@ -210,6 +212,75 @@
 __device__ __forceinline__ float silu_f(float v) { return v * fast_rcp(1.0f + fast_exp2(-v * LOG2E)); }
 __device__ __forceinline__ float sigmoid_f(float v) { return fast_rcp(1.0f + fast_exp2(-v * LOG2E)); }
 
+#define XB_TMO      128
+#define XB_XCNT(j)  (256  + 64 * (j))
+#define XB_XSUB(j)  (1280 + 64 * (j))
+#define XB_XGEN(j)  (2304 + 64 * (j))
+#define XB_TOP      3328
+#define XB_TOPGEN   3392
+#define XCD_BAR_WORDS 3456
+#define XB_SPIN_CAP (1u << 18)
+
+__device__ __forceinline__ unsigned xb_ld(unsigned* p)              { return __hip_atomic_load(p, __ATOMIC_RELAXED, __HIP_MEMORY_SCOPE_AGENT); }
+__device__ __forceinline__ unsigned xb_add(unsigned* p, unsigned v) { return __hip_atomic_fetch_add(p, v, __ATOMIC_RELAXED, __HIP_MEMORY_SCOPE_AGENT); }
+__device__ __forceinline__ unsigned xb_xcc_id() { return (unsigned)__builtin_amdgcn_s_getreg((3 << 11) | 20) & 0xFu; }
+#define XB_SPIN(cond, bar) do { unsigned _sp = 0; while (cond) { __builtin_amdgcn_s_sleep(1); \
+    if ((++_sp & 255u) == 0u) { if (xb_ld(&(bar)[XB_TMO])) break; if (_sp > XB_SPIN_CAP) { atomicAdd(&(bar)[XB_TMO], 1u); break; } } } } while (0)
+
+struct XcdBarrier {
+    unsigned* bar; unsigned x;
+    volatile LAS unsigned* st;
+};
+
+__device__ __forceinline__ XcdBarrier xcd_barrier_post(unsigned* bar, volatile LAS unsigned* st) {
+    XcdBarrier b; b.bar = bar; b.x = xb_xcc_id(); b.st = st;
+    if (threadIdx.x == 0) (void)xb_add(&bar[XB_XCNT(b.x)], 1u);
+    return b;
+}
+__device__ __forceinline__ void xcd_barrier_complete(unsigned* bar, unsigned x, unsigned& nloc, unsigned& nx) {
+    const unsigned G = gridDim.x * gridDim.y * gridDim.z;
+    unsigned sum, cnt, mine, sp = 0u;
+    for (;;) {
+        sum = 0u; cnt = 0u; mine = 0u;
+#pragma unroll
+        for (unsigned j = 0; j < 16; ++j) { const unsigned c = xb_ld(&bar[XB_XCNT(j)]); sum += c; cnt += (c > 0u) ? 1u : 0u; mine = (j == x) ? c : mine; }
+        if (sum == G) break;
+        __builtin_amdgcn_s_sleep(1);
+        if ((++sp & 255u) == 0u) { if (xb_ld(&bar[XB_TMO])) break; if (sp > XB_SPIN_CAP) { atomicAdd(&bar[XB_TMO], 1u); break; } }
+    }
+    nloc = mine > 0u ? mine : 1u; nx = cnt > 0u ? cnt : 1u;
+}
+
+__device__ __forceinline__ void xcd_barrier(const XcdBarrier& b) {
+    asm volatile("s_waitcnt vmcnt(0)" ::: "memory");
+    __syncthreads();
+    if (threadIdx.x == 0) {
+        unsigned* bar = b.bar;
+        __builtin_amdgcn_s_waitcnt(0);
+        unsigned nloc = b.st[0], nx = b.st[1];
+        if (nloc == 0u) { xcd_barrier_complete(bar, b.x, nloc, nx); b.st[0] = nloc; b.st[1] = nx; }
+        const unsigned old = xb_add(&bar[XB_XSUB(b.x)], 1u);
+        const unsigned gen = old / nloc;
+        if (old + 1u == (gen + 1u) * nloc) {
+            __builtin_amdgcn_fence(__ATOMIC_RELEASE, "agent");
+            asm volatile("s_waitcnt vmcnt(0)" ::: "memory");
+            const unsigned og = xb_add(&bar[XB_TOP], 1u);
+            const unsigned tg = og / nx;
+            if (og + 1u == (tg + 1u) * nx) xb_add(&bar[XB_TOPGEN], 1u);
+            else XB_SPIN(xb_ld(&bar[XB_TOPGEN]) == tg, bar);
+            __builtin_amdgcn_fence(__ATOMIC_ACQUIRE, "agent");
+            xb_add(&bar[XB_XGEN(b.x)], 1u);
+            asm volatile("s_waitcnt vmcnt(0)" ::: "memory");
+        } else {
+            XB_SPIN(xb_ld(&bar[XB_XGEN(b.x)]) == gen, bar);
+            __builtin_amdgcn_fence(__ATOMIC_ACQUIRE, "agent");
+            asm volatile("s_waitcnt vmcnt(0)" ::: "memory");
+        }
+    }
+    __syncthreads();
+}
+
+
 struct EpiSwiGLU {
     static constexpr bool PERM = true, AFTER_DRAIN = false;
     bf16_t* U;
@@ -261,8 +332,8 @@
                 const int mp = u.pm * 256 + ai * 128 + wr * 64 + m * 16 + fr;
                 const int g = mp >> 7, pq = (mp >> 6) & 1, cp = mp & 63;
                 bf16_t* rowp;
-                if (u.pn < 128) { const int b = u.pn >> 3, n0 = (u.pn & 7) * 256; rowp = PQT + (size_t)(b * 256 + g * 64 + cp) * 4096 + pq * 2048 + n0 + cl; }
-                else { const int b = u.pn - 128; rowp = PQTC + (size_t)(b * 256 + g * 64 + cp) * 512 + pq * 256 + cl; }
+                if (u.pn < 128) { const int b = u.pn >> 3, n0 = (u.pn & 7) * 256; rowp = PQT + (size_t)(b * 256 + g * 64 + cp) * PQT_LD + pq * 2048 + n0 + cl; }
+                else { const int b = u.pn - 128; rowp = PQTC + (size_t)(b * 256 + g * 64 + cp) * PQTC_LD + pq * 256 + cl; }
 #pragma unroll
                 for (int bj = 0; bj < 2; ++bj) {
                     const f32x4 v0 = acc[ai][bj][m][0], v1 = acc[ai][bj][m][1];
@@ -309,43 +380,49 @@
     }
 };
 
-__device__ __forceinline__ void transpose_tile(LAS unsigned char* lds, const float* src, int ld_src, int col0, int k0, bf16_t* dst, int ld_dst, int r0) {
-    LAS float* t = (LAS float*)lds;
-    const int tid = otid();
-#pragma unroll
-    for (int i = 0; i < 8; ++i) { const int kk = (tid >> 6) + 8 * i, cc = tid & 63; t[kk * 65 + cc] = src[(size_t)(k0 + kk) * ld_src + col0 + cc]; }
-    __syncthreads();
-    { const int r = tid >> 3, c8 = tid & 7; const LAS float* s = t + (8 * c8) * 65 + r;
-      u32x4 o; o.x = pk2(s[0], s[65]); o.y = pk2(s[2 * 65], s[3 * 65]); o.z = pk2(s[4 * 65], s[5 * 65]); o.w = pk2(s[6 * 65], s[7 * 65]);
-      *(u32x4*)(dst + (size_t)(r0 + r) * ld_dst + k0 + 8 * c8) = o; }
-    __syncthreads();
+struct TrItem { const float* src; bf16_t* dst; int ld_src, ld_dst; };
+__device__ __forceinline__ TrItem tr_decode(CParams& p, int it) {
+    constexpr int PER_L = 2 * 704 + 2 * 352 + 224 + 160;
+    unsigned char* ws = p.ws;
+    const int l = it / PER_L; int q = it % PER_L;
+    const float* src; bf16_t* dst; int ld_src, ld_dst, col0, k0, r0;
+    if (q < 2 * 704) { const int f = q / 704; q %= 704; const int rt = q >> 4, kt = q & 15, R0 = rt * 128, tile = R0 >> 8, bj = (R0 >> 7) & 1;
+        src = (bj ? p.w3 : p.w1) + (size_t)(l * 2 + f) * 1024 * FF; ld_src = FF; col0 = 128 * tile; k0 = 64 * kt; dst = (bf16_t*)(ws + WS_W13) + (size_t)(l * 2 + f) * 5632 * 1024; r0 = R0; ld_dst = 1024; }
+    else if (q < 2 * 704 + 2 * 352) { q -= 2 * 704; const int f = q / 352; q %= 352; const int rt = q / 44, kt = q % 44;
+        src = p.w2 + (size_t)(l * 2 + f) * FF * 1024; ld_src = 1024; col0 = 128 * rt; k0 = 64 * kt; dst = (bf16_t*)(ws + WS_W2T) + (size_t)(l * 2 + f) * 1024 * FF; r0 = 128 * rt; ld_dst = FF; }
+    else if (q < 2 * 704 + 2 * 352 + 224) { q -= 2 * 704 + 2 * 352; const int rt = q >> 4, kt = q & 15, R0 = rt * 128;
+        src = p.w_in + (size_t)l * 1024 * 2048; ld_src = 2048; col0 = R0 < 512 ? R0 : R0 + 256; k0 = 64 * kt; dst = (bf16_t*)(ws + WS_WIN) + (size_t)l * 2304 * 1024; r0 = R0; ld_dst = 1024; }
+    int ks = -1;
+    if (q >= 2 * 704 + 2 * 352 + 224) { q -= 2 * 704 + 2 * 352 + 224; const int rt = q / 20, kt = q % 20;
+        src = p.w_out + (size_t)l * 1024 * 1024; ld_src = 1024; col0 = 128 * rt; k0 = 64 * kt; ks = kt < 16 ? 64 * kt : 256 + 64 * (kt - 16); dst = (bf16_t*)(ws + WS_WOUT) + (size_t)l * 1024 * YC_LD; r0 = 128 * rt; ld_dst = YC_LD; }
+    if (ks < 0) ks = k0;
+    TrItem t; t.src = src + (size_t)ks * ld_src + col0; t.dst = dst + (size_t)r0 * ld_dst + k0; t.ld_src = ld_src; t.ld_dst = ld_dst; return t;
 }
 
 __device__ __forceinline__ void phase0(CParams& p, LAS unsigned char* lds) {
     const int tid = otid(), wave = tid >> 6, lane = tid & 63;
     unsigned char* ws = p.ws;
-    constexpr int N_MODS = 288, N_TR_L = 2 * 1408 + 2 * 704 + 448 + 256, N_TR = 2 * N_TR_L, N_FOLD = 256, N_DFT = 2048 + 256, N_ROPE = 1;
-    constexpr int TOTAL = N_MODS + N_TR + N_FOLD + N_DFT + N_ROPE;
-    bool mods_loaded = false;
-    for (int it = obid(); it < TOTAL; it += gridDim.x) {
-        int r = it;
-        if (r < N_MODS) {
-            LAS float* sS = (LAS float*)lds;
-            LAS float* sR = sS + 17 * 1024;
-            if (!mods_loaded) {
-                for (int i = tid; i < 17 * 1024; i += 512) { const float v = (i < 16384) ? p.c[i] : p.c_ctx[i - 16384]; sS[i] = v / (1.0f + __expf(-v)); }
-                __syncthreads(); mods_loaded = true;
-            }
+    const int bid = obid(), G = gridDim.x;
+    if (bid < 288) {
+        LAS float* sS = (LAS float*)lds;
+        LAS float* sR = sS + 17 * 1024;
+        for (int i = tid; i < 17 * 1024; i += 512) { const float v = (i < 16384) ? p.c[i] : p.c_ctx[i - 16384]; sS[i] = v / (1.0f + __expf(-v)); }
+        __syncthreads();
+        for (int r = bid; r < 288; r += G) {
             const int l = r / 144, j0 = (r % 144) * 64, k0 = wave * 128;
             float acc[17];
 #pragma unroll
             for (int q = 0; q < 17; ++q) acc[q] = 0.f;
             const float* wp = p.w_ada + ((size_t)l * 1024 + k0) * NMODC + j0 + lane;
-#pragma unroll 4
-            for (int kk = 0; kk < 128; ++kk) {
-                const float wv = wp[(size_t)kk * NMODC];
-#pragma unroll
-                for (int q = 0; q < 17; ++q) acc[q] += sS[q * 1024 + k0 + kk] * wv;
+#pragma unroll 1
+            for (int kb = 0; kb < 128; kb += 16) {
+                float wv[16];
+#pragma unroll
+                for (int kk = 0; kk < 16; ++kk) wv[kk] = wp[(size_t)(kb + kk) * NMODC];
+#pragma unroll
+                for (int kk = 0; kk < 16; ++kk)
+#pragma unroll
+                    for (int q = 0; q < 17; ++q) acc[q] += sS[q * 1024 + k0 + kb + kk] * wv[kk];
             }
 #pragma unroll
             for (int q = 0; q < 17; ++q) sR[(wave * 17 + q) * 64 + lane] = acc[q];
@@ -358,74 +435,83 @@
                 MOD[(size_t)(l * 17 + q) * NMODC + j0 + ln] = s;
             }
             __syncthreads();
-            continue;
-        }
-        r -= N_MODS;
-        if (mods_loaded) { __syncthreads(); mods_loaded = false; }
-        if (r < N_TR) {
-            const int l = r / N_TR_L; int q = r % N_TR_L;
-            if (q < 2 * 1408) { const int f = q / 1408; q %= 1408; const int rt = q / 16, kt = q % 16; const int R0 = rt * 64, tile = R0 >> 8, w = R0 & 255, bj = w >> 7, cc = w & 127;
-                const float* src = (bj ? p.w3 : p.w1) + (size_t)(l * 2 + f) * 1024 * FF;
-                transpose_tile(lds, src, FF, 128 * tile + cc, kt * 64, (bf16_t*)(ws + WS_W13) + (size_t)(l * 2 + f) * 5632 * 1024, 1024, R0); continue; }
-            q -= 2 * 1408;
-            if (q < 2 * 704) { const int f = q / 704; q %= 704; const int rt = q / 44, kt = q % 44;
-                transpose_tile(lds, p.w2 + (size_t)(l * 2 + f) * FF * 1024, 1024, rt * 64, kt * 64, (bf16_t*)(ws + WS_W2T) + (size_t)(l * 2 + f) * 1024 * FF, FF, rt * 64); continue; }
-            q -= 2 * 704;
-            if (q < 448) { const int rt = q / 16, kt = q % 16; const int R0 = rt * 64; const int col0 = R0 < 512 ? R0 : R0 + 256;
-                transpose_tile(lds, p.w_in + (size_t)l * 1024 * 2048, 2048, col0, kt * 64, (bf16_t*)(ws + WS_WIN) + (size_t)l * 2304 * 1024, 1024, R0); continue; }
-            q -= 448;
-            { const int rt = q / 16, kt = q % 16;
-                transpose_tile(lds, p.w_out + (size_t)l * 1024 * 1024, 1024, rt * 64, kt * 64, (bf16_t*)(ws + WS_WOUT) + (size_t)l * 1024 * 1024, 1024, rt * 64); continue; }
-        }
-        r -= N_TR;
-        if (r < N_FOLD) {
-            const int l = r >> 7, k0 = (r & 127) * 8;
-            LAS float* sW = (LAS float*)lds;
-            LAS float* sC = sW + 2048;
-            for (int i = tid; i < 2048; i += 512) { const int kk = i >> 8, cc = i & 255; sW[i] = p.w_in[((size_t)l * 1024 + k0 + kk) * 2048 + 512 + cc]; }
-            if (tid < 64) sC[tid] = cospif((float)tid * (1.0f / 32.0f));
+        }
+    }
+    {
+        constexpr int N_TR = 2 * (2 * 704 + 2 * 352 + 224 + 160);
+        LAS float* t = (LAS float*)lds;
+        const int lk = tid >> 5, lc = (tid & 31) * 4;
+        const int sr = tid >> 2, sk = (tid & 3) * 16;
+        int it = bid; f32x4 pre[4]; TrItem cur;
+        if (it < N_TR) { cur = tr_decode(p, it);
+#pragma unroll
+            for (int i = 0; i < 4; ++i) pre[i] = *(const f32x4*)(cur.src + (size_t)(lk + 16 * i) * cur.ld_src + lc); }
+        while (it < N_TR) {
+#pragma unroll
+            for (int i = 0; i < 4; ++i) { LAS float* d = t + (lk + 16 * i) * 129 + lc; d[0] = pre[i][0]; d[1] = pre[i][1]; d[2] = pre[i][2]; d[3] = pre[i][3]; }
             __syncthreads();
-            const int g = tid >> 7, j = tid & 127, jj = j & 63, isS = j >> 6;
-            float acc[8];
-#pragma unroll
-            for (int q = 0; q < 8; ++q) acc[q] = 0.f;
-            for (int c = 0; c < 64; ++c) {
-                const int mm = (c * jj) & 63; const float tv = sC[isS ? ((mm - 16) & 63) : mm];
-#pragma unroll
-                for (int q = 0; q < 8; ++q) acc[q] += sW[q * 256 + g * 64 + c] * tv;
+            bf16_t* dp = cur.dst + (size_t)sr * cur.ld_dst + sk;
+            const int nxt = it + G;
+            if (nxt < N_TR) { cur = tr_decode(p, nxt);
+#pragma unroll
+                for (int i = 0; i < 4; ++i) pre[i] = *(const f32x4*)(cur.src + (size_t)(lk + 16 * i) * cur.ld_src + lc); }
+            { const LAS float* s = t + sk * 129 + sr;
+              u32x4 o0, o1;
+              o0.x = pk2(s[0 * 129], s[1 * 129]); o0.y = pk2(s[2 * 129], s[3 * 129]); o0.z = pk2(s[4 * 129], s[5 * 129]); o0.w = pk2(s[6 * 129], s[7 * 129]);
+              o1.x = pk2(s[8 * 129], s[9 * 129]); o1.y = pk2(s[10 * 129], s[11 * 129]); o1.z = pk2(s[12 * 129], s[13 * 129]); o1.w = pk2(s[14 * 129], s[15 * 129]);
+              *(u32x4*)dp = o0; *(u32x4*)(dp + 8) = o1; }
+            __syncthreads();
+            it = nxt;
+        }
+    }
+    for (int r = bid; r < 256; r += G) {
+        const int l = r >> 7, k0 = (r & 127) * 8;
+        LAS float* sW = (LAS float*)lds;
+        LAS float* sC = sW + 2048;
+        for (int i = tid; i < 2048; i += 512) { const int kk = i >> 8, cc = i & 255; sW[i] = p.w_in[((size_t)l * 1024 + k0 + kk) * 2048 + 512 + cc]; }
+        if (tid < 64) sC[tid] = cospif((float)tid * (1.0f / 32.0f));
+        __syncthreads();
+        const int g = tid >> 7, j = tid & 127, jj = j & 63, isS = j >> 6;
+        float acc[8];
+#pragma unroll
+        for (int q = 0; q < 8; ++q) acc[q] = 0.f;
+        for (int c = 0; c < 64; ++c) {
+            const int mm = (c * jj) & 63; const float tv = sC[isS ? ((mm - 16) & 63) : mm];
+#pragma unroll
+            for (int q = 0; q < 8; ++q) acc[q] += sW[q * 256 + g * 64 + c] * tv;
+        }
+        u32x4 o; o.x = pk2(acc[0] * 0.125f, acc[1] * 0.125f); o.y = pk2(acc[2] * 0.125f, acc[3] * 0.125f); o.z = pk2(acc[4] * 0.125f, acc[5] * 0.125f); o.w = pk2(acc[6] * 0.125f, acc[7] * 0.125f);
+        *(u32x4*)((bf16_t*)(ws + WS_WIN) + ((size_t)l * 2304 + 1792 + g * 128 + j) * 1024 + k0) = o;
+        __syncthreads();
+    }
+    {
+        LAS float* tab = (LAS float*)lds;
+        for (int m = tid; m < 2048; m += 512) tab[m] = cospif((float)m * (1.0f / 1024.0f)) * 0.022097086912079608f;
+        __syncthreads();
+        for (int r = bid; r < 2048 + 256; r += G) {
+            if (r < 2048) {
+                float v[8];
+#pragma unroll
+                for (int e = 0; e < 8; ++e) { const int k = tid * 8 + e, idx = (r * (k & 2047)) & 2047; v[e] = tab[k < 2048 ? idx : ((idx + 512) & 2047)]; }
+                u32x4 o; o.x = pk2(v[0], v[1]); o.y = pk2(v[2], v[3]); o.z = pk2(v[4], v[5]); o.w = pk2(v[6], v[7]);
+                *(u32x4*)((bf16_t*)(ws + WS_DFT) + (size_t)r * DFT_LD + tid * 8) = o;
+            } else if (tid < 64) {
+                const int np = r - 2048; const float sc = 2.8284271247461903f;
+                float v[8];
+#pragma unroll
+                for (int e = 0; e < 8; ++e) { const int k = tid * 8 + e, idx = ((np * (k & 255)) & 255) * 8; v[e] = tab[k < 256 ? idx : ((idx + 512) & 2047)] * sc; }
+                u32x4 o; o.x = pk2(v[0], v[1]); o.y = pk2(v[2], v[3]); o.z = pk2(v[4], v[5]); o.w = pk2(v[6], v[7]);
+                *(u32x4*)((bf16_t*)(ws + WS_DFTC) + (size_t)np * DFTC_LD + tid * 8) = o;
             }
-            u32x4 o; o.x = pk2(acc[0] * 0.125f, acc[1] * 0.125f); o.y = pk2(acc[2] * 0.125f, acc[3] * 0.125f); o.z = pk2(acc[4] * 0.125f, acc[5] * 0.125f); o.w = pk2(acc[6] * 0.125f, acc[7] * 0.125f);
-            *(u32x4*)((bf16_t*)(ws + WS_WIN) + ((size_t)l * 2304 + 1792 + g * 128 + j) * 1024 + k0) = o;
-            __syncthreads();
-            continue;
-        }
-        r -= N_FOLD;
-        if (r < N_DFT) {
-            if (r < 2048) { const int np = r; const float sc = 0.022097086912079608f;
-                float v[8];
-#pragma unroll
-                for (int e = 0; e < 8; ++e) { const int k = tid * 8 + e, kk = k & 2047, mm = (np * kk) & 2047; const float a = (float)mm * (1.0f / 1024.0f);
-                    v[e] = (k < 2048 ? cospif(a) : -sinpif(a)) * sc; }
-                u32x4 o; o.x = pk2(v[0], v[1]); o.y = pk2(v[2], v[3]); o.z = pk2(v[4], v[5]); o.w = pk2(v[6], v[7]);
-                *(u32x4*)((bf16_t*)(ws + WS_DFT) + (size_t)np * 4096 + tid * 8) = o;
-            } else if (tid < 64) { const int np = r - 2048; const float sc = 0.0625f;
-                float v[8];
-#pragma unroll
-                for (int e = 0; e < 8; ++e) { const int k = tid * 8 + e, kk = k & 255, mm = (np * kk) & 255; const float a = (float)mm * (1.0f / 128.0f);
-                    v[e] = (k < 256 ? cospif(a) : -sinpif(a)) * sc; }
-                u32x4 o; o.x = pk2(v[0], v[1]); o.y = pk2(v[2], v[3]); o.z = pk2(v[4], v[5]); o.w = pk2(v[6], v[7]);
-                *(u32x4*)((bf16_t*)(ws + WS_DFTC) + (size_t)np * 512 + tid * 8) = o;
-            }
-            continue;
-        }
-        r -= N_DFT;
-        {
-            float* tab = (float*)(ws + WS_ROPE);
-            for (int e = tid; e < 1024; e += 512) { const int pos = e >> 4, i = e & 15;
-                const float inv = fast_exp2(-(float)i * (13.287712379549449f / 16.0f));
-                const float tt = (float)pos * inv * 0.3183098861837907f;
-                tab[2 * e] = cospif(tt); tab[2 * e + 1] = sinpif(tt); }
-        }
+        }
+        __syncthreads();
+    }
+    if (bid == G - 1) {
+        float* rtab = (float*)(ws + WS_ROPE);
+        for (int e = tid; e < 1024; e += 512) { const int pos = e >> 4, i = e & 15;
+            const float inv = fast_exp2(-(float)i * (13.287712379549449f / 16.0f));
+            const float tt = (float)pos * inv * 0.3183098861837907f;
+            rtab[2 * e] = cospif(tt); rtab[2 * e + 1] = sinpif(tt); }
     }
 }
 
@@ -527,7 +613,7 @@
             const float rstd = 1.0f / sqrtf(var + EPSV);
             const f32x4 yn = d * rstd * lg + lb;
             u32x2 o; o.x = pk2(silu_f(yn[0]), silu_f(yn[1])); o.y = pk2(silu_f(yn[2]), silu_f(yn[3]));
-            *(u32x2*)(YCAT + (size_t)(tokbase + t0 + tok) * DM + 4 * lane) = o;
+            *(u32x2*)(YCAT + (size_t)(tokbase + t0 + tok) * YC_LD + 4 * lane) = o;
         }
     }
     __syncthreads();
@@ -654,7 +740,7 @@
     lsum += __shfl_xor(lsum, 16); lsum += __shfl_xor(lsum, 32);
     if (it.has_sink) lsum += fast_exp2((g ? it.sink1 : it.sink0) * LOG2E - mrun);
     const float inv = 1.0f / lsum;
-    bf16_t* op = YCAT + (size_t)(it.qtok0 + wq * 16 + fr) * DM + (g ? it.ocol1 : it.ocol0) + 4 * fq;
+    bf16_t* op = YCAT + (size_t)(it.qtok0 + wq * 16 + fr) * YC_LD + (g ? it.ocol1 : it.ocol0) + 4 * fq;
 #pragma unroll
     for (int db = 0; db < 4; ++db) { u32x2 w; w.x = pk2(o[db][0] * inv, o[db][1] * inv); w.y = pk2(o[db][2] * inv, o[db][3] * inv); *(u32x2*)(op + 16 * db) = w; }
     __syncthreads();
@@ -662,13 +748,13 @@
 
 constexpr int C_UA = 0, C_QN = 512, C_KN = 768, C_VN = 1024, C_QS = 1280, C_KS = 1536, C_VS = 1664;
 
-__device__ __forceinline__ void mix_items(CParams& p, LAS unsigned char* lds, int l) {
+__device__ __forceinline__ void mix_items(CParams& p, LAS unsigned char* lds, int l, int sub) {
     const int n_attn = (l == 0) ? 2304 : 2048;
     const int n_conv = (l == 0) ? 1024 + 128 : 1024;
     const int start = (obid() + 128) % gridDim.x;
     for (int i = start; i < n_attn + n_conv; i += gridDim.x) {
         if (i >= n_attn) {
-            if constexpr ((MIXMASK & 4) == 0) continue;
+            if (!(sub & 4)) continue;
             const int ci = i - n_attn;
             if (ci < 1024) conv_item(p, lds, l, ci >> 6, ci & 63);
             else { const int cj = ci - 1024; conv_item(p, lds, l, 16 + (cj >> 3), cj & 7); }
@@ -702,7 +788,7 @@
               it.qcol1 = it.qcol0 + 64; it.ocol1 = it.ocol0 + 64; it.kcol0 = it.kcol1 = C_KS + 64 * kvh; it.vcol0 = it.vcol1 = C_VS + 64 * kvh; }
             it.has_sink = 1; it.nloc = 0; it.ctxtok0 = TL + b * 256;
         }
-        if constexpr ((MIXMASK & 2) != 0) attn_item(p, lds, l, it);
+        if (sub & 2) attn_item(p, lds, l, it);
     }
 }
 
@@ -711,7 +797,7 @@
 #define PHMASK 0xff
 #endif
 
-__device__ __forceinline__ void run_phase(CParams& p, LAS unsigned char* lds, int ph) {
+__device__ __forceinline__ void run_phase(CParams& p, LAS unsigned char* lds, int ph, int sub) {
     unsigned char* ws = p.ws;
     bf16_t* YH = (bf16_t*)(ws + WS_YH); bf16_t* U = (bf16_t*)(ws + WS_R1); bf16_t* PROJ = (bf16_t*)(ws + WS_PROJ); bf16_t* YCAT = (bf16_t*)(ws + WS_YCAT);
     float* XC = (float*)(ws + WS_XC); const float* MOD = (const float*)(ws + WS_MOD);
@@ -719,7 +805,7 @@
     if (ph == 0) { if constexpr ((PHMASK & 1) != 0) phase0(p, lds); return; }
     if (ph == 1) {
         if constexpr ((PHMASK & 2) == 0) return;
-        ew_pass(p.x, p.ctx, p.out, XC, nullptr, nullptr, 0.f, nullptr, YH, p.norm_g, MOD, MOD + 1024, TA); return;
+        ew_pass(p.x, p.ctx, nullptr, nullptr, nullptr, nullptr, 0.f, nullptr, YH, p.norm_g, MOD, MOD + 1024, TA); return;
     }
     const int l = (ph - 2) / 10, k = (ph - 2) % 10;
     const float* MODL = MOD + (size_t)l * 17 * NMODC; const float* NG = p.norm_g + (size_t)l * 6 * DM;
@@ -728,14 +814,15 @@
     case 0: case 7: {
         if constexpr ((PHMASK & 4) == 0) break;
         const int f = (k == 7), M = f ? rows_late : TA;
-        pg8::Gemm g{YH, (const bf16_t*)(ws + WS_W13) + (size_t)(l * 2 + f) * 5632 * 1024, M, 5632, 1024};
+        pg8::Gemm g{YH, (const bf16_t*)(ws + WS_W13) + (size_t)(l * 2 + f) * 5632 * 1024, M, 5632, 1024, 1024, 1024};
         pg8::StaticOrder S; S.init(M, 5632, G, c); EpiSwiGLU E{U};
         pg8::gemm_phase<EpiSwiGLU, pg8::StaticOrder, true, true>(lds, g, S, E);
     } break;
     case 1: case 8: case 5: {
         if constexpr ((PHMASK & 8) == 0) break;
         const bool isout = (k == 5); const int f = (k == 8), M = (k == 1) ? TA : rows_late;
-        pg8::Gemm g{isout ? YCAT : U, isout ? (const bf16_t*)(ws + WS_WOUT) + (size_t)l * 1024 * 1024 : (const bf16_t*)(ws + WS_W2T) + (size_t)(l * 2 + f) * 1024 * FF, M, 1024, isout ? 1024 : FF};
+        const int Kd = isout ? YC_LD : FF;
+        pg8::Gemm g{isout ? YCAT : U, isout ? (const bf16_t*)(ws + WS_WOUT) + (size_t)l * 1024 * YC_LD : (const bf16_t*)(ws + WS_W2T) + (size_t)(l * 2 + f) * 1024 * FF, M, 1024, Kd, Kd, Kd};
         pg8::StaticOrder S; S.init(M, 1024, G, c); EpiBf16Tile E{YH, 1024, 0, 256};
         pg8::gemm_phase<EpiBf16Tile, pg8::StaticOrder, true, true>(lds, g, S, E);
     } break;
@@ -748,28 +835,31 @@
         const float* shift = (k == 2) ? MODL + 3 * 1024 : (k == 6 ? MODL + 6 * 1024 : MOD + 17 * NMODC);
         const float* scale = (k == 2) ? MODL + 4 * 1024 : (k == 6 ? MODL + 7 * 1024 : MOD + 17 * NMODC + 1024);
         float* outp = p.out;
-        ew_pass(outp, XC, outp, XC, YH, NG + ni * DM, (k == 6) ? 1.0f : 0.5f, MODL + gi * 1024, lastl ? nullptr : YH, gpre, shift, scale, nrows);
+        const bool first = (l == 0 && k == 2);
+        ew_pass(first ? p.x : outp, first ? p.ctx : XC, outp, XC, YH, NG + ni * DM, (k == 6) ? 1.0f : 0.5f, MODL + gi * 1024, lastl ? nullptr : YH, gpre, shift, scale, nrows);
     } break;
     case 3: {
         if constexpr ((PHMASK & 16) == 0) break;
         const bf16_t* W = (const bf16_t*)(ws + WS_WIN) + (size_t)l * 2304 * 1024;
-        { pg8::Gemm g{YH, W, TA, NP, 1024}; pg8::StaticOrder S; S.init(TA, NP, G, c); EpiWin E{PROJ, (const float*)(ws + WS_ROPE)};
+        { pg8::Gemm g{YH, W, TA, NP, 1024, 1024, 1024}; pg8::StaticOrder S; S.init(TA, NP, G, c); EpiWin E{PROJ, (const float*)(ws + WS_ROPE)};
           pg8::gemm_phase<EpiWin, pg8::StaticOrder, true, true>(lds, g, S, E); }
-        { const int N = (l == 0) ? TA : TL; pg8::Gemm g{W + (size_t)1792 * 1024, YH, 512, N, 1024}; pg8::StaticOrder S; S.init(512, N, G, (c + 16) % G);
+        { const int N = (l == 0) ? TA : TL; pg8::Gemm g{W + (size_t)1792 * 1024, YH, 512, N, 1024, 1024, 1024}; pg8::StaticOrder S; S.init(512, N, G, (c + 16) % G);
           EpiPQ E{(bf16_t*)(ws + WS_PQT), (bf16_t*)(ws + WS_PQTC)};
           pg8::gemm_phase<EpiPQ, pg8::StaticOrder, true, true>(lds, g, S, E); }
     } break;
     case 4: {
         if constexpr ((PHMASK & 32) == 0) break;
-        if constexpr ((MIXMASK & 1) != 0)
-        for (int v = 0; v < ((l == 0) ? 2 : 1); ++v) {
-            pg8::Gemm g = v == 0 ? pg8::Gemm{(const bf16_t*)(ws + WS_DFT), (const bf16_t*)(ws + WS_PQT), 2048, 4096, 4096}
-                                 : pg8::Gemm{(const bf16_t*)(ws + WS_DFTC), (const bf16_t*)(ws + WS_PQTC), 256, 4096, 512};
-            pg8::StaticOrder S; S.init(g.M, g.N, G, v == 0 ? c : (c + G - 128) % G);
-            EpiBf16Tile E = v == 0 ? EpiBf16Tile{YCAT + 256, 1024, 2048, 0} : EpiBf16Tile{YCAT + (size_t)TL * DM + 256, 1024, 256, 0};
+        if (sub & 1)
+        for (int v = 0; v < ((l == 0) ? 4 : 2); ++v) {
+            const int hs = v & 1, isc = v >> 1;
+            const bf16_t* Ap = isc ? (const bf16_t*)(ws + WS_DFTC) + hs * 256 : (const bf16_t*)(ws + WS_DFT) + hs * 2048;
+            const bf16_t* Bp = isc ? (const bf16_t*)(ws + WS_PQTC) + hs * 256 : (const bf16_t*)(ws + WS_PQT) + hs * 2048;
+            pg8::Gemm g{Ap, Bp, isc ? 256 : 2048, 4096, isc ? 256 : 2048, isc ? DFTC_LD : DFT_LD, isc ? PQTC_LD : PQT_LD};
+            pg8::StaticOrder S; S.init(g.M, g.N, G, isc ? (c + G - 16 * hs) % G : (c + G - 128 * hs) % G);
+            EpiBf16Tile E{YCAT + (isc ? (size_t)TL * YC_LD : 0) + (hs ? 1024 : 256), YC_LD, isc ? 256 : 2048, 0};
             pg8::gemm_phase<EpiBf16Tile, pg8::StaticOrder, true, true>(lds, g, S, E);
         }
-        if constexpr ((MIXMASK & 6) != 0) mix_items(p, lds, l);
+        if (sub & 6) mix_items(p, lds, l, sub);
     } break;
     }
 }
@@ -778,11 +868,23 @@
     extern __shared__ __attribute__((aligned(16))) unsigned char lds_raw[];
     LAS unsigned char* lds = (LAS unsigned char*)lds_raw;
     cg::grid_group grid = cg::this_grid();
+    if (ph1 < 0) grid.sync();
+    volatile LAS unsigned* xst = (volatile LAS unsigned*)(lds + 131072);
+    if (threadIdx.x < 4) xst[threadIdx.x] = 0u;
+    __syncthreads();
+    XcdBarrier xb = xcd_barrier_post((unsigned*)(p.ws + WS_BAR), xst);
     for (int ph = ph0; ph < ph1; ++ph) {
         CParams* q = (CParams*)__builtin_amdgcn_kernarg_segment_ptr(); asm volatile("" : "+s"(q));
-        run_phase(*q, lds, ph);
-        if (ph + 1 < ph1) grid.sync();
-    }
+        run_phase(*q, lds, ph, 7);
+#ifdef DUPK
+        { const int kind = ph == 0 ? 10 : (ph == 1 ? 11 : (ph - 2) % 10);
+          if ((DUPK >> kind) & 1) { xcd_barrier(xb); run_phase(*q, lds, ph, DUPSUB); } }
+#endif
+        if (ph + 1 < ph1) xcd_barrier(xb);
+    }
+#ifdef XSYNC
+    for (int i = 0; i < XSYNC; ++i) xcd_barrier(xb);
+#endif
 }
 
 #ifndef ONE_LAUNCH
@@ -802,6 +904,7 @@
         grid = cus;
     }
     if (grid < 0) return;
+    (void)hipMemsetAsync((unsigned char*)d_ws + WS_BAR, 0, 3456 * 4, stream);
     Params p{};
     p.x = (const float*)d_in[0]; p.c = (const float*)d_in[1]; p.ctx = (const float*)d_in[2]; p.c_ctx = (const float*)d_in[3];
     p.w_ada = (const float*)d_in[4]; p.b_ada = (const float*)d_in[5]; p.norm_g = (const float*)d_in[6];
```
